# Optimization experiments

Measured on AMD Instinct MI355X. Metric: run time of the kernel, lower is better.

Reference implementation:

```python
import jax
import jax.numpy as jnp
from jax import lax
import numpy as np

D_MODEL = 1024
BATCH = 8
SEQ = 4096
DEPTH = 2

HEAD_DIM = 64
ROT_DIM = HEAD_DIM // 4
ROPE_THETA = 500000.0
NORM_EPS = 1e-6
NEG_INF = -1e30
ATTN_SCALE = HEAD_DIM ** -0.5
Q_CHUNK = 32

N_BRANCH = 3
BRANCH_HEADS = 8
BRANCH_WIDTH = BRANCH_HEADS * HEAD_DIM

DIL_PATTERNS = ((128, 1), (512, 4), (2048, 16))
N_GROUPS_A = len(DIL_PATTERNS)

IDX_HEADS = 8
IDX_DIM = 64
IDX_ROT = IDX_DIM // 4
IDX_TOPK_MAX = 256

MOBA_BLOCK = 256
MOBA_TOPK = 3

A_QKV_COLS = 3 * N_GROUPS_A * BRANCH_WIDTH
B_QKV_COLS = 3 * BRANCH_WIDTH
IDX_Q_COLS = IDX_HEADS * IDX_DIM
IDX_K_COLS = IDX_DIM
IDX_W_COLS = IDX_HEADS
C_QKV_COLS = 3 * BRANCH_WIDTH
SILU_GATE_COLS = N_BRANCH * BRANCH_WIDTH
MERGE_GATE_COLS = N_BRANCH * D_MODEL
IN_COLS = (A_QKV_COLS, B_QKV_COLS, IDX_Q_COLS, IDX_K_COLS, IDX_W_COLS,
           C_QKV_COLS, SILU_GATE_COLS, MERGE_GATE_COLS)
N_IN = sum(IN_COLS)
SPLIT_POINTS = tuple(int(c) for c in np.cumsum(IN_COLS)[:-1])


def rms_norm(x, g):
    xf = x.astype(jnp.float32)
    y = xf * lax.rsqrt(jnp.mean(xf * xf, axis=-1, keepdims=True) + NORM_EPS)
    return (y * g.astype(jnp.float32)).astype(x.dtype)


def rope_tables(positions, rot_dim):
    inv = ROPE_THETA ** (-jnp.arange(0, rot_dim, 2, dtype=jnp.float32) / rot_dim)
    ang = positions.astype(jnp.float32)[..., None] * inv
    return jnp.cos(ang)[:, :, None, :], jnp.sin(ang)[:, :, None, :]


def partial_rope(x, cos, sin):
    half = cos.shape[-1]
    xf = x.astype(jnp.float32)
    x1, x2, rest = xf[..., :half], xf[..., half:2 * half], xf[..., 2 * half:]
    out = jnp.concatenate([x1 * cos - x2 * sin, x2 * cos + x1 * sin, rest], axis=-1)
    return out.astype(x.dtype)


def banded_attention(q, k, v, band):
    N, n, dh = q.shape
    nb = -(-n // band)
    pad = nb * band - n
    qb = jnp.pad(q, ((0, 0), (0, pad), (0, 0))).reshape(N, nb, band, dh)
    kp = jnp.pad(k, ((0, 0), (band, pad), (0, 0)))
    vp = jnp.pad(v, ((0, 0), (band, pad), (0, 0)))

    def windows(t):
        return jnp.concatenate([t[:, :-band].reshape(N, nb, band, dh),
                                t[:, band:].reshape(N, nb, band, dh)], axis=2)

    kw, vw = windows(kp), windows(vp)
    s = jnp.einsum('nbqd,nbkd->nbqk', qb, kw, preferred_element_type=jnp.float32) * ATTN_SCALE
    i = jnp.arange(band)[:, None]
    j = jnp.arange(2 * band)[None, :]
    dist = i + band - j
    blk = jnp.arange(nb)[:, None, None]
    valid = (dist >= 0) & (dist <= band) & ((blk > 0) | (j >= band))
    s = jnp.where(valid, s, NEG_INF)
    m = jnp.max(s, axis=-1, keepdims=True)
    p = jnp.exp(s - m)
    den = jnp.sum(p, axis=-1, keepdims=True)
    o = jnp.einsum('nbqk,nbkd->nbqd', (p / den).astype(v.dtype), vw)
    lse = (m + jnp.log(den))[..., 0]
    return o.reshape(N, nb * band, dh)[:, :n], lse.reshape(N, nb * band)[:, :n]


def dilated_attention(q, k, v):
    B, S, _, dh = q.shape
    H = BRANCH_HEADS
    q = q.reshape(B, S, N_GROUPS_A, H, dh)
    k = k.reshape(B, S, N_GROUPS_A, H, dh)
    v = v.reshape(B, S, N_GROUPS_A, H, dh)
    outs, lses = [], []
    for g, (window, dil) in enumerate(DIL_PATTERNS):
        n = S // dil

        def fold(t):
            return t[:, :, g].reshape(B, n, dil, H, dh).transpose(0, 2, 3, 1, 4).reshape(B * dil * H, n, dh)

        o, lse = banded_attention(fold(q), fold(k), fold(v), window // dil)
        outs.append(o.reshape(B, dil, H, n, dh).transpose(0, 3, 1, 2, 4).reshape(B, S, H, dh))
        lses.append(lse.reshape(B, dil, H, n).transpose(0, 3, 1, 2).reshape(B, S, H))
    o = jnp.stack(outs, axis=2)
    wts = jax.nn.softmax(jnp.stack(lses, axis=2), axis=2)
    return jnp.einsum('bsgh,bsghd->bshd', wts.astype(o.dtype), o)


def dsa_attention(q, k, v, q_idx, k_idx, w_idx):
    B, S, H, dh = q.shape
    topk = min(IDX_TOPK_MAX, S // 4)
    b_i = jnp.arange(B)[:, None, None]
    s_pos = jnp.arange(S)
    k_idx32 = k_idx.astype(jnp.float32)

    def chunk(c):
        t0 = c * Q_CHUNK
        qc = lax.dynamic_slice_in_dim(q, t0, Q_CHUNK, axis=1)
        qi = lax.dynamic_slice_in_dim(q_idx, t0, Q_CHUNK, axis=1).astype(jnp.float32)
        wi = lax.dynamic_slice_in_dim(w_idx, t0, Q_CHUNK, axis=1).astype(jnp.float32)
        t = t0 + jnp.arange(Q_CHUNK)
        logits = jnp.einsum('bqhd,bsd->bqhs', qi, k_idx32) * (IDX_DIM ** -0.5)
        score = jnp.einsum('bqh,bqhs->bqs', wi * (IDX_HEADS ** -0.5), jax.nn.relu(logits))
        score = jnp.where(s_pos[None, None, :] <= t[None, :, None], score, NEG_INF)
        _, idx = lax.top_k(score, topk)
        ok = idx <= t[None, :, None]
        ks = k[b_i, idx]
        vs = v[b_i, idx]
        s = jnp.einsum('bqhd,bqkhd->bqhk', qc, ks, preferred_element_type=jnp.float32) * ATTN_SCALE
        s = jnp.where(ok[:, :, None, :], s, NEG_INF)
        p = jax.nn.softmax(s, axis=-1)
        return jnp.einsum('bqhk,bqkhd->bqhd', p.astype(v.dtype), vs)

    out = lax.map(chunk, jnp.arange(S // Q_CHUNK))
    return out.transpose(1, 0, 2, 3, 4).reshape(B, S, H, dh)


def moba_attention(q, k, v):
    B, S, H, dh = q.shape
    nblk = -(-S // MOBA_BLOCK)
    pad = nblk * MOBA_BLOCK - S
    kp = jnp.pad(k, ((0, 0), (0, pad), (0, 0), (0, 0)))
    vp = jnp.pad(v, ((0, 0), (0, pad), (0, 0), (0, 0)))
    kb = kp.reshape(B, nblk, MOBA_BLOCK, H, dh).transpose(0, 3, 1, 2, 4)
    vb = vp.reshape(B, nblk, MOBA_BLOCK, H, dh).transpose(0, 3, 1, 2, 4)
    kmean = jnp.mean(kb.astype(jnp.float32), axis=3)
    topb = min(MOBA_TOPK, nblk - 1)
    b_i = jnp.arange(B)[:, None, None, None]
    h_i = jnp.arange(H)[None, :, None, None]
    blk_ids = jnp.arange(nblk)
    in_blk = jnp.arange(MOBA_BLOCK)

    def chunk(c):
        t0 = c * Q_CHUNK
        qc = lax.dynamic_slice_in_dim(q, t0, Q_CHUNK, axis=1).transpose(0, 2, 1, 3)
        t = t0 + jnp.arange(Q_CHUNK)
        own = t0 // MOBA_BLOCK
        k_own = lax.dynamic_index_in_dim(kb, own, axis=2, keepdims=False)
        v_own = lax.dynamic_index_in_dim(vb, own, axis=2, keepdims=False)
        s_own = jnp.einsum('bhqd,bhkd->bhqk', qc, k_own, preferred_element_type=jnp.float32) * ATTN_SCALE
        causal = (own * MOBA_BLOCK + in_blk)[None, :] <= t[:, None]
        s_own = jnp.where(causal, s_own, NEG_INF)
        if topb > 0:
            gate = jnp.einsum('bhqd,bhnd->bhqn', qc.astype(jnp.float32), kmean)
            gate = jnp.where(blk_ids < own, gate, NEG_INF)
            _, bidx = lax.top_k(gate, topb)
            okb = bidx < own
            ks = kb[b_i, h_i, bidx]
            vs = vb[b_i, h_i, bidx]
            s_sel = jnp.einsum('bhqd,bhqnkd->bhqnk', qc, ks, preferred_element_type=jnp.float32) * ATTN_SCALE
            s_sel = jnp.where(okb[..., None], s_sel, NEG_INF).reshape(B, H, Q_CHUNK, topb * MOBA_BLOCK)
            p = jax.nn.softmax(jnp.concatenate([s_sel, s_own], axis=-1), axis=-1).astype(v.dtype)
            p_sel = p[..., :topb * MOBA_BLOCK].reshape(B, H, Q_CHUNK, topb, MOBA_BLOCK)
            p_own = p[..., topb * MOBA_BLOCK:]
            o = (jnp.einsum('bhqnk,bhqnkd->bhqd', p_sel, vs)
                 + jnp.einsum('bhqk,bhkd->bhqd', p_own, v_own))
        else:
            p_own = jax.nn.softmax(s_own, axis=-1).astype(v.dtype)
            o = jnp.einsum('bhqk,bhkd->bhqd', p_own, v_own)
        return o.transpose(0, 2, 1, 3)

    out = lax.map(chunk, jnp.arange(S // Q_CHUNK))
    return out.transpose(1, 0, 2, 3, 4).reshape(B, S, H, dh)


def hybrid_layer(x, cos, sin, cos_i, sin_i, norm_g, w_in, qk_g, w_br, w_out):
    B, S, _ = x.shape
    h = rms_norm(x, norm_g)
    proj = jnp.einsum('bsd,dc->bsc', h, w_in)
    a_qkv, b_qkv, q_idx, k_idx, w_idx, c_qkv, z, g = jnp.split(proj, SPLIT_POINTS, axis=-1)

    def heads(t, n_heads):
        t = t.reshape(B, S, 3, n_heads, HEAD_DIM)
        return t[:, :, 0], t[:, :, 1], t[:, :, 2]

    def prep_qk(q, k, mixer):
        q = partial_rope(rms_norm(q, qk_g[mixer, 0]), cos, sin)
        k = partial_rope(rms_norm(k, qk_g[mixer, 1]), cos, sin)
        return q, k

    qa, ka, va = heads(a_qkv, N_GROUPS_A * BRANCH_HEADS)
    qa, ka = prep_qk(qa, ka, 0)
    o_a = dilated_attention(qa, ka, va)

    qb, kb, vb = heads(b_qkv, BRANCH_HEADS)
    qb, kb = prep_qk(qb, kb, 1)
    q_idx = partial_rope(q_idx.reshape(B, S, IDX_HEADS, IDX_DIM), cos_i, sin_i)
    k_idx = partial_rope(k_idx[:, :, None, :], cos_i, sin_i)[:, :, 0]
    o_b = dsa_attention(qb, kb, vb, q_idx, k_idx, w_idx)

    qc, kc, vc = heads(c_qkv, BRANCH_HEADS)
    qc, kc = prep_qk(qc, kc, 2)
    o_c = moba_attention(qc, kc, vc)

    o = jnp.stack([o_a, o_b, o_c], axis=2).reshape(B, S, N_BRANCH, BRANCH_WIDTH)
    o = o * jax.nn.silu(z.reshape(B, S, N_BRANCH, BRANCH_WIDTH))
    y = jnp.einsum('bsnc,ncd->bsnd', o, w_br)
    gate = jax.nn.sigmoid(g.reshape(B, S, N_BRANCH, D_MODEL))
    merged = jnp.sum(gate * y, axis=2)
    return x + jnp.einsum('bsd,de->bse', merged, w_out)


def setup_inputs(seed: int = 0) -> dict:
    key = jax.random.key(seed)
    ks = jax.random.split(key, 7)
    x = jax.random.normal(ks[0], (BATCH, SEQ, D_MODEL), jnp.float32)
    offsets = jax.random.randint(ks[1], (BATCH, 1), 0, 2048, dtype=jnp.int32)
    positions = (offsets + jnp.arange(SEQ, dtype=jnp.int32)[None, :]).astype(jnp.int32)
    norm_g = 1.0 + 0.1 * jax.random.normal(ks[2], (DEPTH, D_MODEL), jnp.float32)
    w_in = jax.random.normal(ks[3], (DEPTH, D_MODEL, N_IN), jnp.float32) * (D_MODEL ** -0.5)
    qk_g = 1.0 + 0.1 * jax.random.normal(ks[4], (DEPTH, N_BRANCH, 2, HEAD_DIM), jnp.float32)
    w_br = jax.random.normal(ks[5], (DEPTH, N_BRANCH, BRANCH_WIDTH, D_MODEL), jnp.float32) * (BRANCH_WIDTH ** -0.5)
    w_out = jax.random.normal(ks[6], (DEPTH, D_MODEL, D_MODEL), jnp.float32) * (D_MODEL ** -0.5)
    return {'x': x, 'positions': positions, 'norm_g': norm_g, 'w_in': w_in,
            'qk_g': qk_g, 'w_br': w_br, 'w_out': w_out}


def reference(x, positions, norm_g, w_in, qk_g, w_br, w_out):
    cos, sin = rope_tables(positions, ROT_DIM)
    cos_i, sin_i = rope_tables(positions, IDX_ROT)
    for layer in range(DEPTH):
        x = hybrid_layer(x, cos, sin, cos_i, sin_i, norm_g[layer], w_in[layer],
                         qk_g[layer], w_br[layer], w_out[layer])
    return x
```

## Files before the change

kernel.hip:

```cpp
#include <hip/hip_runtime.h>
#include <hip/hip_cooperative_groups.h>
#include <cstdio>
#include <cstdint>
namespace cg = cooperative_groups;

typedef unsigned short bf16_t;
typedef short bf16x8 __attribute__((ext_vector_type(8)));
typedef short s16x4 __attribute__((ext_vector_type(4)));
typedef float f32x4 __attribute__((ext_vector_type(4)));
typedef float f32x16 __attribute__((ext_vector_type(16)));
typedef unsigned u32x4 __attribute__((ext_vector_type(4)));
typedef unsigned u32x2 __attribute__((ext_vector_type(2)));
#define DI __device__ __forceinline__

constexpr int S = 4096, DM = 1024, NB = 8, DEPTH = 2;
constexpr int NIN = 12872, NPAD = 13056;
constexpr int BG = 2, TG = BG * S, NGRP = NB / BG;
constexpr int NTHREADS = 512;
constexpr int SHM_BYTES = 131072;
constexpr float QSCALE = 0.125f * 1.4426950408889634f;
constexpr float LN2F = 0.6931471805599453f;
constexpr int SEL_CAP = 768;

constexpr size_t al256(size_t x) { return (x + 255) & ~(size_t)255; }
constexpr size_t OFF_WTIN = 0;
constexpr size_t OFF_WTBR = OFF_WTIN + al256((size_t)DEPTH * NPAD * DM * 2);
constexpr size_t OFF_WTOUT = OFF_WTBR + al256((size_t)DEPTH * 3 * DM * 512 * 2);
constexpr size_t OFF_CS = OFF_WTOUT + al256((size_t)DEPTH * DM * DM * 2);
constexpr size_t OFF_XB = OFF_CS + al256((size_t)NB * S * 8 * 8);
constexpr size_t OFF_SS = OFF_XB + al256((size_t)TG * DM * 2);
constexpr size_t OFF_QA = OFF_SS + al256((size_t)TG * 8 * 4);
constexpr size_t OFF_KA = OFF_QA + al256((size_t)TG * 1536 * 2);
constexpr size_t OFF_VA = OFF_KA + al256((size_t)TG * 1536 * 2);
constexpr size_t OFF_QB = OFF_VA + al256((size_t)TG * 1536 * 2);
constexpr size_t OFF_KB = OFF_QB + al256((size_t)TG * 512 * 2);
constexpr size_t OFF_VB = OFF_KB + al256((size_t)TG * 512 * 2);
constexpr size_t OFF_QC = OFF_VB + al256((size_t)TG * 512 * 2);
constexpr size_t OFF_KC = OFF_QC + al256((size_t)TG * 512 * 2);
constexpr size_t OFF_VC = OFF_KC + al256((size_t)TG * 512 * 2);
constexpr size_t OFF_IQ = OFF_VC + al256((size_t)TG * 512 * 2);
constexpr size_t OFF_IK = OFF_IQ + al256((size_t)TG * 512 * 2);
constexpr size_t OFF_IW = OFF_IK + al256((size_t)TG * 64 * 2);
constexpr size_t OFF_SZ = OFF_IW + al256((size_t)TG * 8 * 4);
constexpr size_t OFF_SG = OFF_SZ + al256((size_t)TG * 1536 * 2);
constexpr size_t OFF_OA = OFF_SG + al256((size_t)TG * 3072 * 2);
constexpr size_t OFF_LSE = OFF_OA + al256((size_t)3 * TG * 512 * 2);
constexpr size_t OFF_MASK = OFF_LSE + al256((size_t)3 * TG * 8 * 4);
constexpr size_t OFF_KM = OFF_MASK + al256((size_t)BG * S * (S / 8));
constexpr size_t OFF_MF = OFF_KM + al256((size_t)BG * 8 * 16 * 64 * 2 * 2);
constexpr size_t OFF_MB = OFF_MF + al256((size_t)TG * DM * 4);
constexpr size_t OFF_BAR = OFF_MB + al256((size_t)TG * DM * 2);
constexpr size_t WS_NEED = OFF_BAR + 256;

struct Params {
    const float* x; const int* pos; const float* norm_g; const float* w_in; const float* qk_g; const float* w_br; const float* w_out;
    float* out; char* ws; int dupmask; int pad_;
};

DI int ltid() { int t = threadIdx.x; asm volatile("" : "+v"(t)); return t; }
DI unsigned cvt_pk_bf16(float lo, float hi) { unsigned r; asm volatile("v_cvt_pk_bf16_f32 %0, %1, %2" : "=v"(r) : "v"(lo), "v"(hi)); return r; }
DI bf16_t f2bf(float x) { return (bf16_t)(cvt_pk_bf16(x, 0.f) & 0xffffu); }
DI float bf2f(bf16_t v) { return __uint_as_float(((unsigned)v) << 16); }
DI float fexp2(float x) { return __builtin_amdgcn_exp2f(x); }
DI float shx(float v, int mask) { const int l = ltid() & 63; return __int_as_float(__builtin_amdgcn_ds_bpermute((l ^ mask) << 2, __float_as_int(v))); }
DI float wave_sum(float v) { for (int o = 32; o > 0; o >>= 1) v += shx(v, o); return v; }
DI int f2sort(float f) { int i = __float_as_int(f); return i ^ ((i >> 31) & 0x7fffffff); }
DI float sort2f(int i) { return __int_as_float(i ^ ((i >> 31) & 0x7fffffff)); }
#define MFMA32(a, b, c) __builtin_amdgcn_mfma_f32_32x32x16_bf16((a), (b), (c), 0, 0, 0)
#define MFMA16(a, b, c) __builtin_amdgcn_mfma_f32_16x16x32_bf16((a), (b), (c), 0, 0, 0)

DI void grid_barrier(unsigned* cnt, unsigned& target, unsigned G) {
    __syncthreads();
    target += G;
    if (threadIdx.x == 0) {
        __threadfence();
        __hip_atomic_fetch_add(cnt, 1u, __ATOMIC_RELAXED, __HIP_MEMORY_SCOPE_AGENT);
        while (__hip_atomic_load(cnt, __ATOMIC_RELAXED, __HIP_MEMORY_SCOPE_AGENT) < target) __builtin_amdgcn_s_sleep(2);
        __threadfence();
    }
    __syncthreads();
}

DI int src_col_of_group(int hg) { return hg <= 104 ? hg * 64 : (hg <= 200 ? 6728 + (hg - 105) * 64 : 6720); }

DI void convert_tile(const float* src, int ld_src, int k0, int n_src0, int n_valid, const float* kscale, bf16_t* dst, int ld_dst, int n_dst0, float* tl  ) {
    const int tid = ltid();
    __syncthreads();
#pragma unroll
    for (int i = 0; i < 8; ++i) {
        int e = tid + i * 512, kk = e >> 6, nn = e & 63;
        float v = 0.f;
        if (nn < n_valid) { v = src[(size_t)(k0 + kk) * ld_src + n_src0 + nn]; if (kscale) v *= kscale[k0 + kk]; }
        tl[kk * 65 + nn] = v;
    }
    __syncthreads();
#pragma unroll
    for (int i = 0; i < 4; ++i) {
        int e = tid + i * 512, nn = e >> 5, kp = (e & 31) * 2;
        unsigned w = cvt_pk_bf16(tl[kp * 65 + nn], tl[(kp + 1) * 65 + nn]);
        *(unsigned*)(dst + (size_t)(n_dst0 + nn) * ld_dst + k0 + kp) = w;
    }
}

DI void xprep_tokens(const float* xsrc  , bf16_t* xb, float* ss, int tok_begin, int tok_end) {
    const int lane = ltid() & 63, wid = ltid() >> 6;
    for (int t = tok_begin + wid; t < tok_end; t += 8) {
        const float* xr = xsrc + (size_t)t * DM;
        float sum = 0.f;
#pragma unroll
        for (int i = 0; i < 4; ++i) {
            f32x4 v = *(const f32x4*)(xr + i * 256 + lane * 4);
            sum += v[0] * v[0] + v[1] * v[1] + v[2] * v[2] + v[3] * v[3];
            u32x2 w; w[0] = cvt_pk_bf16(v[0], v[1]); w[1] = cvt_pk_bf16(v[2], v[3]);
            *(u32x2*)(xb + (size_t)t * DM + i * 256 + lane * 4) = w;
        }
        sum = wave_sum(sum);
        if (lane < 8) ss[(size_t)t * 8 + lane] = lane == 0 ? sum : 0.f;
    }
}

DI void phase_prep(const Params& p, char* shm) {
    char* ws = p.ws;
    const int G = gridDim.x, bid = blockIdx.x, tid = ltid();
    float2* cs = (float2*)(ws + OFF_CS);
    for (int e = bid * NTHREADS + tid; e < NB * S * 8; e += G * NTHREADS) {
        int i = e & 7, t = e >> 3;
        float inv = powf(500000.0f, -(float)(2 * i) / 16.0f);
        float ang = (float)p.pos[t] * inv;
        double rev = (double)ang * 0.15915494309189535;
        rev -= floor(rev);
        float rf = (float)rev;
        cs[e] = make_float2(__builtin_amdgcn_cosf(rf), __builtin_amdgcn_sinf(rf));
    }
    float* tl = (float*)shm;
    const int n_in_tiles = DEPTH * 16 * 204, n_br_tiles = DEPTH * 3 * 8 * 16, n_out_tiles = DEPTH * 16 * 16;
    for (int it = bid; it < n_in_tiles + n_br_tiles + n_out_tiles; it += G) {
        if (it < n_in_tiles) {
            int l = it / (16 * 204), r = it % (16 * 204), hg = r / 16, kt = r % 16;
            int nvalid = hg <= 200 ? 64 : (hg == 201 ? 8 : 0);
            convert_tile(p.w_in + (size_t)l * DM * NIN, NIN, kt * 64, src_col_of_group(hg), nvalid, p.norm_g + l * DM,
                         (bf16_t*)(ws + OFF_WTIN) + (size_t)l * NPAD * DM, DM, hg * 64, tl);
        } else if (it < n_in_tiles + n_br_tiles) {
            int r = it - n_in_tiles; int ln = r / 128, q = r % 128, kt = q / 16, nt = q % 16;
            convert_tile(p.w_br + (size_t)ln * 512 * DM, DM, kt * 64, nt * 64, 64, nullptr, (bf16_t*)(ws + OFF_WTBR) + (size_t)ln * DM * 512, 512, nt * 64, tl);
        } else {
            int r = it - n_in_tiles - n_br_tiles; int l = r / 256, q = r % 256, kt = q / 16, nt = q % 16;
            convert_tile(p.w_out + (size_t)l * DM * DM, DM, kt * 64, nt * 64, 64, nullptr, (bf16_t*)(ws + OFF_WTOUT) + (size_t)l * DM * DM, DM, nt * 64, tl);
        }
    }
    int per = (TG + G - 1) / G;
    int tb = bid * per, te = tb + per < TG ? tb + per : TG;
    xprep_tokens(p.x, (bf16_t*)(ws + OFF_XB), (float*)(ws + OFF_SS), tb, te);
}

constexpr int BM = 256, BK = 64, HALF = 128, NXCD = 8, WGM = 8, HT = HALF * BK;
DI int lds_byte(int r, int c) { int st = (r >> 4) * 2 + (c >> 5), rr = r & 15, cc = c & 31, ob = rr * 64 + cc * 2; return st * 1024 + (ob ^ (((ob >> 9) & 1) << 5)); }
DI void stage_rc(int b, int& R, int& C) { int st = b / 1024, sb = b % 1024, swz = sb ^ (((sb >> 9) & 1) << 5); R = (st >> 1) * 16 + swz / 64; C = (st & 1) * 32 + (swz % 64) / 2; }

#define SA(b, h) (shm + ((b) * 2 + (h)) * HT)
#define SB(b, h) (shm + (4 + (b) * 2 + (h)) * HT)
DI void glds16(const void* sbase, unsigned voff, unsigned lds_dst) {
    unsigned keep;
    asm volatile("s_mov_b32 %0, m0\n\ts_mov_b32 m0, %3\n\ts_nop 0\n\tglobal_load_lds_dwordx4 %1, %2\n\ts_mov_b32 m0, %0"
                 : "=&s"(keep) : "v"(voff), "s"(sbase), "s"(lds_dst) : "memory");
}
#define STAGE(P, BASE, LD, br, kt, VOFF) do { const bf16_t* _gp = (BASE) + (size_t)(br) * (LD) + (size_t)(kt) * BK; \
    const unsigned _l0 = (unsigned)(size_t)(P) + wbase16; \
    glds16(_gp, VOFF[0], _l0); glds16(_gp, VOFF[1], _l0 + 8192u); } while (0)
#define LDA(dst, b, h) _Pragma("unroll") for (int m = 0; m < 4; ++m) _Pragma("unroll") for (int k = 0; k < 2; ++k) \
    dst[m][k] = *reinterpret_cast<const bf16x8*>((char*)SA(b, h) + lds_byte(wr * 64 + m * 16 + fr, k * 32 + fq * 8))
#define LDB(dst, b, h) _Pragma("unroll") for (int n = 0; n < 2; ++n) _Pragma("unroll") for (int k = 0; k < 2; ++k) \
    dst[n][k] = *reinterpret_cast<const bf16x8*>((char*)SB(b, h) + lds_byte(wc * 32 + n * 16 + fr, k * 32 + fq * 8))
#define MMA(ai, bj, At, Bt_) do { __builtin_amdgcn_s_setprio(1); \
    _Pragma("unroll") for (int m = 0; m < 4; ++m) _Pragma("unroll") for (int n = 0; n < 2; ++n) _Pragma("unroll") for (int k = 0; k < 2; ++k) \
      acc[ai][bj][m][n] = MFMA16(At[m][k], Bt_[n][k], acc[ai][bj][m][n]); \
    __builtin_amdgcn_s_setprio(0); } while (0)
#define WAIT_V(n) asm volatile("s_waitcnt vmcnt(" #n ")" ::: "memory")
#define WAIT_L(n) asm volatile("s_waitcnt lgkmcnt(" #n ")" ::: "memory")
#define BAR __builtin_amdgcn_s_barrier()
#define SCHED __builtin_amdgcn_sched_barrier(0)

DI int fold_tok(int rho, int sh) { const int b = rho >> 12, rb = rho & (S - 1); return (b << 12) + (((rb & ((S >> sh) - 1)) << sh) + (rb >> (12 - sh))); }
template <bool FOLD, class Epi>
DI void gemm_phase(const bf16_t* __restrict__ Abase, int lda, size_t a_sub, int M, const bf16_t* __restrict__ Bbase, int ldb, size_t b_sub, int N, int K, int nsub,
                   Epi& epi, __attribute__((address_space(3))) bf16_t* shm) {
    const int nM = M / BM, nN = N / BM, nwg = nM * nN;
    const int wid = ltid() >> 6, lane = ltid() & 63, wr = wid >> 2, wc = wid & 3, fr = lane & 15, fq = lane >> 4;
    const int nt = K / BK;
    unsigned voffA[2], voffB0[2], voffB1[2];
    const unsigned wbase16 = __builtin_amdgcn_readfirstlane((ltid() & ~63u) * 16u);
    int strR[2], strC[2];
#pragma unroll
    for (int i = 0; i < 2; ++i) { stage_rc(ltid() * 16 + i * 8192, strR[i], strC[i]); voffA[i] = (unsigned)(strR[i] * lda + strC[i]) * 2u; }
    for (int L = blockIdx.x; L < nwg; L += gridDim.x) {
        int wgid = L;
        { int q = nwg / NXCD, r = nwg % NXCD, xcd = wgid % NXCD, off = wgid / NXCD; wgid = (xcd < r ? xcd * (q + 1) : r * (q + 1) + (xcd - r) * q) + off; }
        const int nig = WGM * nN, gid = wgid / nig, fm = gid * WGM, gsz = min(nM - fm, WGM);
        const int pm = fm + ((wgid % nig) % gsz), pn = (wgid % nig) / gsz, brow = pm * BM, bcol = pn * BM;
        {
            const int sh = (FOLD && pm < 18) ? 2 * ((pm % 6) >> 1) : 0;
#pragma unroll
            for (int i = 0; i < 2; ++i) {
                voffB0[i] = (unsigned)(fold_tok(bcol + strR[i], sh) * ldb + strC[i]) * 2u;
                voffB1[i] = (unsigned)(fold_tok(bcol + HALF + strR[i], sh) * ldb + strC[i]) * 2u;
            }
        }
        for (int sub = 0; sub < nsub; ++sub) {
            const bf16_t* A = Abase + (size_t)sub * a_sub;
            const bf16_t* Bt = Bbase + (size_t)sub * b_sub;
            f32x4 acc[2][2][4][2] = {};
            bf16x8 At[4][2], B0[2][2], B1[2][2];
            STAGE(SB(0, 0), Bt, ldb, 0, 0, voffB0); STAGE(SA(0, 0), A, lda, brow, 0, voffA);
            STAGE(SB(0, 1), Bt, ldb, 0, 0, voffB1); STAGE(SA(0, 1), A, lda, brow + HALF, 0, voffA);
            if (wr == 1) BAR;
            WAIT_V(4); BAR;
            STAGE(SB(1, 0), Bt, ldb, 0, 1, voffB0); STAGE(SA(1, 0), A, lda, brow, 1, voffA); STAGE(SB(1, 1), Bt, ldb, 0, 1, voffB1);
            WAIT_V(6); BAR;
            for (int t = 0; t < nt - 2; t += 2) {
                LDB(B0, 0, 0); SCHED; LDA(At, 0, 0); STAGE(SA(1, 1), A, lda, brow + HALF, t + 1, voffA);
                WAIT_L(8); BAR; WAIT_L(0); MMA(0, 0, At, B0); BAR; SCHED;
                LDB(B1, 0, 1); STAGE(SB(0, 0), Bt, ldb, 0, t + 2, voffB0);
                BAR; WAIT_L(0); MMA(0, 1, At, B1); BAR;
                LDA(At, 0, 1); STAGE(SA(0, 0), A, lda, brow, t + 2, voffA);
                BAR; WAIT_L(0); MMA(1, 0, At, B0); BAR; SCHED;
                STAGE(SB(0, 1), Bt, ldb, 0, t + 2, voffB1);
                WAIT_V(6); BAR; MMA(1, 1, At, B1); BAR;
                LDB(B0, 1, 0); SCHED; LDA(At, 1, 0); STAGE(SA(0, 1), A, lda, brow + HALF, t + 2, voffA);
                WAIT_L(8); BAR; WAIT_L(0); MMA(0, 0, At, B0); BAR; SCHED;
                LDB(B1, 1, 1); STAGE(SB(1, 0), Bt, ldb, 0, t + 3, voffB0);
                BAR; WAIT_L(0); MMA(0, 1, At, B1); BAR;
                LDA(At, 1, 1); STAGE(SA(1, 0), A, lda, brow, t + 3, voffA);
                BAR; WAIT_L(0); MMA(1, 0, At, B0); BAR; SCHED;
                STAGE(SB(1, 1), Bt, ldb, 0, t + 3, voffB1);
                WAIT_V(6); BAR; MMA(1, 1, At, B1); BAR;
            }
            { LDB(B0, 0, 0); LDA(At, 0, 0); STAGE(SA(1, 1), A, lda, brow + HALF, nt - 1, voffA);
              BAR; WAIT_L(0); MMA(0, 0, At, B0); BAR;
              LDB(B1, 0, 1); BAR; WAIT_L(0); MMA(0, 1, At, B1); BAR;
              LDA(At, 0, 1); WAIT_V(4); BAR; WAIT_L(0); MMA(1, 0, At, B0); MMA(1, 1, At, B1); BAR; }
            { LDB(B0, 1, 0); LDA(At, 1, 0); WAIT_V(2); BAR; WAIT_L(0); MMA(0, 0, At, B0); BAR;
              LDB(B1, 1, 1); WAIT_V(0); BAR; WAIT_L(0); MMA(0, 1, At, B1); BAR;
              LDA(At, 1, 1); BAR; WAIT_L(0); MMA(1, 0, At, B0); MMA(1, 1, At, B1); BAR; }
            if (wr == 0) BAR;
            { int t2 = ltid();
              const int wid2 = t2 >> 6, lane2 = t2 & 63;
              epi(acc, brow, bcol, sub, wid2 >> 2, wid2 & 3, lane2 & 15, lane2 >> 4); }
        }
    }
}

struct EpiIn {
    const Params* p; int layer; int gtok0;
    DI void operator()(const f32x4 (&acc)[2][2][4][2], int brow, int bcol, int sub, int wr, int wc, int fr, int fq) const {
        char* ws = p->ws;
        const float* ss = (const float*)(ws + OFF_SS);
        const float2* cs = (const float2*)(ws + OFF_CS);
        const int lane = ltid() & 63;
#pragma unroll
        for (int bj = 0; bj < 2; ++bj)
#pragma unroll
            for (int n = 0; n < 2; ++n) {
                const int rho = bcol + bj * 128 + wc * 32 + n * 16 + fr;
                const int pm_ = brow >> 8;
                const int shf = pm_ < 18 ? 2 * ((pm_ % 6) >> 1) : 0;
                const int tl = fold_tok(rho, shf);
                const f32x4 s0 = *(const f32x4*)(ss + (size_t)tl * 8), s1 = *(const f32x4*)(ss + (size_t)tl * 8 + 4);
                const float rstd = rsqrtf((s0[0] + s0[1] + s0[2] + s0[3] + s1[0] + s1[1] + s1[2] + s1[3]) * (1.0f / DM) + 1e-6f);
                const int bl = tl >> 12, s = tl & (S - 1), rb = rho & (S - 1);
                const int tg = gtok0 + tl;
#pragma unroll
                for (int ai = 0; ai < 2; ++ai) {
                    const int hg = (brow + ai * 128 + wr * 64) >> 6;
                    float v[16];
#pragma unroll
                    for (int m = 0; m < 4; ++m)
#pragma unroll
                        for (int j = 0; j < 4; ++j) v[m * 4 + j] = acc[ai][bj][m][n][j] * rstd;
                    int kind;
                    int mixer = 0, isk = 0, hh = 0, H = 8; size_t qoff = 0, koff = 0, voff = 0;
                    if (hg < 72) { mixer = 0; H = 24; qoff = OFF_QA; koff = OFF_KA; voff = OFF_VA; kind = hg < 48 ? 0 : 1; isk = hg >= 24; hh = hg % 24; }
                    else if (hg < 96) { mixer = 1; qoff = OFF_QB; koff = OFF_KB; voff = OFF_VB; kind = hg < 88 ? 0 : 1; isk = hg >= 80; hh = (hg - 72) & 7; }
                    else if (hg < 105) { kind = 2; isk = hg == 104; hh = hg - 96; }
                    else if (hg < 129) { mixer = 2; qoff = OFF_QC; koff = OFF_KC; voff = OFF_VC; kind = hg < 121 ? 0 : 1; isk = hg >= 113; hh = (hg - 105) & 7; }
                    else if (hg < 153) kind = 3;
                    else if (hg < 201) kind = 4;
                    else kind = hg == 201 ? 5 : 6;

                    if (kind == 0 || kind == 2) {
                        if (kind == 0) {
                            float sq = 0.f;
#pragma unroll
                            for (int i = 0; i < 16; ++i) sq += v[i] * v[i];
                            sq += shx(sq, 16); sq += shx(sq, 32);
                            const float rn = rsqrtf(sq * (1.0f / 64) + 1e-6f);
                            const float* gq = p->qk_g + ((size_t)(layer * 3 + mixer) * 2 + isk) * 64;
#pragma unroll
                            for (int m = 0; m < 4; ++m) {
                                const f32x4 g4 = *(const f32x4*)(gq + m * 16 + fq * 4);
#pragma unroll
                                for (int j = 0; j < 4; ++j) v[m * 4 + j] *= rn * g4[j];
                            }
                        }
                        {
                            const int ib = (fq & 1) * 4;
                            const f32x4 c01 = *(const f32x4*)(cs + (size_t)tg * 8 + ib), c23 = *(const f32x4*)(cs + (size_t)tg * 8 + ib + 2);
                            const float cj[4] = {c01[0], c01[2], c23[0], c23[2]}, sj[4] = {c01[1], c01[3], c23[1], c23[3]};
#pragma unroll
                            for (int j = 0; j < 4; ++j) {
                                const float mine = v[j], other = shx(mine, 32);
                                v[j] = fq < 2 ? mine * cj[j] - other * sj[j] : mine * cj[j] + other * sj[j];
                            }
                        }
                        bf16_t* dst;
                        if (kind == 0) {
                            const float sc = isk ? 1.0f : QSCALE;
#pragma unroll
                            for (int i = 0; i < 16; ++i) v[i] *= sc;
                            if (isk) dst = (bf16_t*)(ws + koff) + ((size_t)(bl * H + hh) * 128 + (rb >> 5)) * 2048 + (size_t)(rb & 31) * 8;
                            else dst = (bf16_t*)(ws + qoff) + ((size_t)(bl * H + hh) * S + rb) * 64;
                        } else {
                            dst = isk ? (bf16_t*)(ws + OFF_IK) + (size_t)tl * 64 : (bf16_t*)(ws + OFF_IQ) + ((size_t)(bl * 8 + hh) * S + s) * 64;
                        }
                        const bool kfrag = kind == 0 && isk;
#pragma unroll
                        for (int m = 0; m < 4; ++m) {
                            u32x2 w; w[0] = cvt_pk_bf16(v[m * 4], v[m * 4 + 1]); w[1] = cvt_pk_bf16(v[m * 4 + 2], v[m * 4 + 3]);
                            if (kfrag) *(u32x2*)(dst + (m * 64 + (fq >> 1) * 32) * 8 + (fq & 1) * 4) = w;
                            else *(u32x2*)(dst + m * 16 + fq * 4) = w;
                        }
                    } else if (kind == 1) {
                        const int k5 = rb & 31;
                        bf16_t* dst = (bf16_t*)(ws + voff) + ((size_t)(bl * H + hh) * 128 + (rb >> 5)) * 2048 + ((k5 >> 4) * 64 + ((k5 >> 2) & 1) * 32) * 8 + ((k5 >> 3) & 1) * 4 + (k5 & 3);
#pragma unroll
                        for (int m = 0; m < 4; ++m)
#pragma unroll
                            for (int j = 0; j < 4; ++j) dst[((m >> 1) * 128 + (m & 1) * 16 + fq * 4 + j) * 8] = f2bf(v[m * 4 + j]);
                    } else if (kind == 3 || kind == 4) {
                        bf16_t* dst = kind == 3 ? (bf16_t*)(ws + OFF_SZ) + (size_t)tl * 1536 + (hg - 129) * 64 : (bf16_t*)(ws + OFF_SG) + (size_t)tl * 3072 + (hg - 153) * 64;
#pragma unroll
                        for (int i = 0; i < 16; ++i) { const float sg = 1.0f / (1.0f + __expf(-v[i])); v[i] = kind == 3 ? v[i] * sg : sg; }
#pragma unroll
                        for (int m = 0; m < 4; ++m) {
                            u32x2 w; w[0] = cvt_pk_bf16(v[m * 4], v[m * 4 + 1]); w[1] = cvt_pk_bf16(v[m * 4 + 2], v[m * 4 + 3]);
                            *(u32x2*)(dst + m * 16 + fq * 4) = w;
                        }
                    } else if (kind == 5) {
                        if (fq < 2) { f32x4 o = {v[0], v[1], v[2], v[3]}; *(f32x4*)((float*)(ws + OFF_IW) + (size_t)tl * 8 + fq * 4) = o; }
                    }
                }
            }
        (void)lane; (void)sub;
    }
};

struct EpiBr {
    const Params* p;
    DI void operator()(const f32x4 (&acc)[2][2][4][2], int brow, int bcol, int sub, int wr, int wc, int fr, int fq) const {
        char* ws = p->ws;
        const bf16_t* sg = (const bf16_t*)(ws + OFF_SG);
        float* mf = (float*)(ws + OFF_MF);
        bf16_t* mb = (bf16_t*)(ws + OFF_MB);
#pragma unroll
        for (int bj = 0; bj < 2; ++bj)
#pragma unroll
            for (int n = 0; n < 2; ++n) {
                const int tl = bcol + bj * 128 + wc * 32 + n * 16 + fr;
#pragma unroll
                for (int ai = 0; ai < 2; ++ai)
#pragma unroll
                    for (int m = 0; m < 4; ++m) {
                        const int e = brow + ai * 128 + wr * 64 + m * 16 + fq * 4;
                        const u32x2 gw = *(const u32x2*)(sg + (size_t)tl * 3072 + sub * 1024 + e);
                        f32x4 g4 = {__uint_as_float(gw[0] << 16), __uint_as_float(gw[0] & 0xffff0000u), __uint_as_float(gw[1] << 16), __uint_as_float(gw[1] & 0xffff0000u)};
                        f32x4 r = acc[ai][bj][m][n] * g4;
                        float* mp = mf + (size_t)tl * DM + e;
                        if (sub > 0) r += *(const f32x4*)mp;
                        if (sub < 2) *(f32x4*)mp = r;
                        else { u32x2 w; w[0] = cvt_pk_bf16(r[0], r[1]); w[1] = cvt_pk_bf16(r[2], r[3]); *(u32x2*)(mb + (size_t)tl * DM + e) = w; }
                    }
                asm volatile("" ::: "memory");
            }
    }
};

struct EpiOut {
    const Params* p; int layer; int gtok0; bool st;
    DI void operator()(const f32x4 (&acc)[2][2][4][2], int brow, int bcol, int sub, int wr, int wc, int fr, int fq) const {
        char* ws = p->ws;
        const float* xin = layer == 0 ? p->x : p->out;
        bf16_t* xb = (bf16_t*)(ws + OFF_XB);
        float* ss = (float*)(ws + OFF_SS);
#pragma unroll
        for (int bj = 0; bj < 2; ++bj)
#pragma unroll
            for (int n = 0; n < 2; ++n) {
                const int tl = bcol + bj * 128 + wc * 32 + n * 16 + fr;
                const size_t tg = (size_t)gtok0 + tl;
                float sq = 0.f;
#pragma unroll
                for (int ai = 0; ai < 2; ++ai)
#pragma unroll
                    for (int m = 0; m < 4; ++m) {
                        const int e = brow + ai * 128 + wr * 64 + m * 16 + fq * 4;
                        f32x4 r = *(const f32x4*)(xin + tg * DM + e) + acc[ai][bj][m][n];
                        if (st) *(f32x4*)(p->out + tg * DM + e) = r;
                        if (layer == 0 && st) {
                            sq += r[0] * r[0] + r[1] * r[1] + r[2] * r[2] + r[3] * r[3];
                            u32x2 w; w[0] = cvt_pk_bf16(r[0], r[1]); w[1] = cvt_pk_bf16(r[2], r[3]);
                            *(u32x2*)(xb + (size_t)tl * DM + e) = w;
                        }
                    }
                if (layer == 0 && st) {
                    sq += shx(sq, 16); sq += shx(sq, 32);
                    if (fq == 0) ss[(size_t)tl * 8 + (brow >> 8) * 2 + wr] = sq;
                }
            }
        (void)sub;
    }
};

DI void select_chunk(const Params& p, int bl, int c, char* shm) {
    char* ws = p.ws;
    const bf16_t* IQ = (const bf16_t*)(ws + OFF_IQ);
    const bf16_t* IK = (const bf16_t*)(ws + OFF_IK);
    const float* IW = (const float*)(ws + OFF_IW);
    unsigned* hist = (unsigned*)shm; unsigned* bits = (unsigned*)(shm + 16384);
    int* ctl = (int*)(shm + 24576); int* cnt = ctl, *mn = ctl + 16, *mx = ctl + 32, *bsel = ctl + 48, *needp = ctl + 64;
    u32x2* list = (u32x2*)(shm + 32768);
    const int tid = ltid(), lane = tid & 63, w = tid >> 6, q = lane & 15, g = lane >> 4;
    const int t0 = c * 16, tq = t0 + q;
    __syncthreads();
    for (int i = tid; i < 16 * 256 + 16 * 128; i += NTHREADS) hist[i] = 0;
    if (tid < 16) { cnt[tid] = 0; mn[tid] = 0x7fffffff; mx[tid] = (int)0x80000000; }
    bf16x8 qf[8][2]; float wq[8];
#pragma unroll
    for (int hd = 0; hd < 8; ++hd) {
        const bf16_t* qp = IQ + ((size_t)(bl * 8 + hd) * S + tq) * 64 + g * 8;
        qf[hd][0] = *(const bf16x8*)qp; qf[hd][1] = *(const bf16x8*)(qp + 32);
        wq[hd] = IW[(size_t)(bl * S + tq) * 8 + hd];
    }
    auto score = [&](int kt) -> f32x4 {
        const bf16_t* kp = IK + ((size_t)bl * S + kt * 16 + q) * 64 + g * 8;
        const bf16x8 k0 = *(const bf16x8*)kp, k1 = *(const bf16x8*)(kp + 32);
        f32x4 sc = {0.f, 0.f, 0.f, 0.f};
#pragma unroll
        for (int hd = 0; hd < 8; ++hd) {
            f32x4 a = {0.f, 0.f, 0.f, 0.f};
            a = MFMA16(k0, qf[hd][0], a); a = MFMA16(k1, qf[hd][1], a);
#pragma unroll
            for (int j = 0; j < 4; ++j) sc[j] += wq[hd] * fmaxf(a[j], 0.f);
        }
        return sc;
    };
    __syncthreads();
    {
        float lo = 3.0e38f, hi = -3.0e38f;
        for (int kt = w; kt <= c; kt += 8) {
            const f32x4 sc = score(kt);
#pragma unroll
            for (int j = 0; j < 4; ++j) if (kt * 16 + 4 * g + j <= tq) { lo = fminf(lo, sc[j]); hi = fmaxf(hi, sc[j]); }
        }
        lo = fminf(lo, shx(lo, 16)); lo = fminf(lo, shx(lo, 32));
        hi = fmaxf(hi, shx(hi, 16)); hi = fmaxf(hi, shx(hi, 32));
        if (g == 0) { atomicMin(&mn[q], f2sort(lo)); atomicMax(&mx[q], f2sort(hi)); }
    }
    __syncthreads();
    const float rlo = sort2f(mn[q]), rhi = sort2f(mx[q]);
    const float rscale = rhi > rlo ? 256.0f / (rhi - rlo) : 0.f;
    for (int kt = w; kt <= c; kt += 8) {
        const f32x4 sc = score(kt);
#pragma unroll
        for (int j = 0; j < 4; ++j) if (kt * 16 + 4 * g + j <= tq) {
            int b = (int)((sc[j] - rlo) * rscale); b = b > 255 ? 255 : (b < 0 ? 0 : b);
            atomicAdd(&hist[q * 256 + b], 1u);
        }
    }
    __syncthreads();
    {
        const int row = tid >> 5, i = tid & 31;
        unsigned c8[8]; unsigned tot = 0;
#pragma unroll
        for (int k = 0; k < 8; ++k) { c8[k] = hist[row * 256 + i * 8 + k]; tot += c8[k]; }
        unsigned above = 0;
        {
            unsigned run = tot;
#pragma unroll
            for (int o = 1; o < 32; o <<= 1) { const int l_ = tid & 63; unsigned v = (unsigned)__builtin_amdgcn_ds_bpermute(((l_ + o) & 63) << 2, (int)run); if (i + o < 32) run += v; }
            above = run - tot;
        }
        const int trow = t0 + row; const unsigned need = trow + 1 < 256 ? trow + 1 : 256;
        if (above < need && above + tot >= need) {
            unsigned a = above;
#pragma unroll
            for (int k = 7; k >= 0; --k) { if (a < need && a + c8[k] >= need) { bsel[row] = i * 8 + k; needp[row] = (int)(need - a); } a += c8[k]; }
        }
    }
    __syncthreads();
    const int bstar = bsel[q];
    for (int kt = w; kt <= c; kt += 8) {
        const f32x4 sc = score(kt);
        unsigned nib = 0;
#pragma unroll
        for (int j = 0; j < 4; ++j) if (kt * 16 + 4 * g + j <= tq) {
            int b = (int)((sc[j] - rlo) * rscale); b = b > 255 ? 255 : (b < 0 ? 0 : b);
            if (b > bstar) nib |= 1u << j;
            else if (b == bstar) { int pos = atomicAdd(&cnt[q], 1); if (pos < SEL_CAP) { u32x2 e; e[0] = (unsigned)f2sort(sc[j]) ^ 0x80000000u; e[1] = kt * 16 + 4 * g + j; list[q * SEL_CAP + pos] = e; } }
        }
        if (nib) atomicOr(&bits[q * 128 + (kt >> 1)], nib << ((kt & 1) * 16 + 4 * g));
    }
    __syncthreads();
    {
        const int row = tid >> 5, i = tid & 31;
        int n = cnt[row]; n = n < SEL_CAP ? n : SEL_CAP;
        const int need = needp[row];
        for (int a = i; a < n; a += 32) {
            const u32x2 ea = list[row * SEL_CAP + a];
            int rank = 0;
            for (int b = 0; b < n; ++b) { const u32x2 eb = list[row * SEL_CAP + b]; rank += (eb[0] > ea[0]) || (eb[0] == ea[0] && eb[1] < ea[1]); }
            if (rank < need) atomicOr(&bits[row * 128 + (ea[1] >> 5)], 1u << (ea[1] & 31));
        }
    }
    __syncthreads();
    unsigned* mask = (unsigned*)(ws + OFF_MASK) + ((size_t)bl * S + t0) * 128;
    for (int i = tid; i < 16 * 128; i += NTHREADS) mask[i] = bits[i];
}

DI void kmean_item(const Params& p, int bl, int h, int n, char* shm) {
    char* ws = p.ws;
    const bf16_t* K = (const bf16_t*)(ws + OFF_KC) + ((size_t)(bl * 8 + h) * 128 + n * 8) * 2048;
    float* red = (float*)shm;
    const int tid = ltid(), d = tid & 63, part = tid >> 6;
    float s = 0.f;
    for (int k = 0; k < 32; ++k) s += bf2f(K[(size_t)part * 2048 + ((d >> 4) * 64 + ((d >> 3) & 1) * 32 + k) * 8 + (d & 7)]);
    __syncthreads();
    red[part * 64 + d] = s;
    __syncthreads();
    if (tid < 64) {
        float t = 0.f;
        for (int k = 0; k < 8; ++k) t += red[k * 64 + tid];
        t *= (1.0f / 256);
        bf16_t hi = f2bf(t); bf16_t lo = f2bf(t - bf2f(hi));
        bf16_t* km = (bf16_t*)(ws + OFF_KM) + (((size_t)(bl * 8 + h) * 16 + n) * 2) * 64;
        km[tid] = hi; km[64 + tid] = lo;
    }
}

struct AttnAcc { f32x16 o0, o1; float m, l; };
DI void attn_init(AttnAcc& a) {
#pragma unroll
    for (int i = 0; i < 16; ++i) { a.o0[i] = 0.f; a.o1[i] = 0.f; }
    a.m = -1.0e30f; a.l = 0.f;
}
struct KVFrag { bf16x8 k[4]; bf16x8 v[2][2]; };
DI void kv_load(KVFrag& f, const bf16_t* Kt, const bf16_t* Vt, int lane) {
#pragma unroll
    for (int kk = 0; kk < 4; ++kk) f.k[kk] = *(const bf16x8*)(Kt + (kk * 64 + lane) * 8);
#pragma unroll
    for (int db = 0; db < 2; ++db)
#pragma unroll
        for (int u = 0; u < 2; ++u) f.v[db][u] = *(const bf16x8*)(Vt + ((db * 2 + u) * 64 + lane) * 8);
}
DI void attn_step(AttnAcc& a, const KVFrag& f, const bf16x8 (&qf)[4], unsigned vm) {
    f32x16 st;
#pragma unroll
    for (int i = 0; i < 16; ++i) st[i] = 0.f;
#pragma unroll
    for (int kk = 0; kk < 4; ++kk) st = MFMA32(f.k[kk], qf[kk], st);
    float mx = st[0];
#pragma unroll
    for (int i = 1; i < 16; ++i) mx = fmaxf(mx, st[i]);
    mx = fmaxf(mx, shx(mx, 32));
    const float mn = fmaxf(a.m, mx);
    const float alpha = fexp2(a.m - mn);
    a.m = mn;
    float pv[16]; float ps = 0.f;
#pragma unroll
    for (int i = 0; i < 16; ++i) { float e = fexp2(st[i] - mn); e = (vm >> i) & 1u ? e : 0.f; pv[i] = e; ps += e; }
    a.l = a.l * alpha + ps;
#pragma unroll
    for (int i = 0; i < 16; ++i) { a.o0[i] *= alpha; a.o1[i] *= alpha; }
    u32x4 p0, p1;
#pragma unroll
    for (int i = 0; i < 4; ++i) { p0[i] = cvt_pk_bf16(pv[2 * i], pv[2 * i + 1]); p1[i] = cvt_pk_bf16(pv[8 + 2 * i], pv[8 + 2 * i + 1]); }
    const bf16x8 pf0 = __builtin_bit_cast(bf16x8, p0), pf1 = __builtin_bit_cast(bf16x8, p1);
    a.o0 = MFMA32(f.v[0][0], pf0, a.o0); a.o0 = MFMA32(f.v[0][1], pf1, a.o0);
    a.o1 = MFMA32(f.v[1][0], pf0, a.o1); a.o1 = MFMA32(f.v[1][1], pf1, a.o1);
}
DI void load_q(bf16x8 (&qf)[4], const bf16_t* Qrow, int h) {
#pragma unroll
    for (int kk = 0; kk < 4; ++kk) qf[kk] = *(const bf16x8*)(Qrow + kk * 16 + h * 8);
}
DI int koff(int i, int h) { return 8 * (i >> 2) + 4 * h + (i & 3); }

DI void attn_a_item(const Params& p, int bl, int hh, int rb) {
    char* ws = p.ws;
    const int lane = ltid() & 63, w = ltid() >> 6, r = lane & 31, h = lane >> 5;
    const int g = hh >> 3, sh = 2 * g, n = S >> sh;
    const int row0 = rb * 256 + w * 32;
    const int rr = row0 / n, m0 = row0 % n;
    const bf16_t* Q = (const bf16_t*)(ws + OFF_QA) + (size_t)(bl * 24 + hh) * S * 64;
    const bf16_t* K = (const bf16_t*)(ws + OFF_KA) + (size_t)(bl * 24 + hh) * S * 64;
    const bf16_t* Vt = (const bf16_t*)(ws + OFF_VA) + (size_t)(bl * 24 + hh) * 64 * S;
    bf16x8 qf[4]; load_q(qf, Q + (size_t)(row0 + r) * 64, h);
    AttnAcc a; attn_init(a);
    const int kfirst = m0 >= 128 ? 0 : (128 - m0) / 32;
    const int tile0 = (rr * n + m0 - 128) / 32 + 0;
    KVFrag f; kv_load(f, K + (size_t)(tile0 + kfirst) * 2048, Vt + (size_t)(tile0 + kfirst) * 2048, lane);
    for (int k = kfirst; k < 5; ++k) {
        KVFrag fn; const int kn = k + 1 < 5 ? k + 1 : k;
        kv_load(fn, K + (size_t)(tile0 + kn) * 2048, Vt + (size_t)(tile0 + kn) * 2048, lane);
        const int mk0 = m0 - 128 + 32 * k;
        unsigned vm = 0xffffu;
        if (k == 0 || k == 4) {
            vm = 0;
#pragma unroll
            for (int i = 0; i < 16; ++i) { const int d = (m0 + r) - (mk0 + koff(i, h)); if (d >= 0 && d <= 128) vm |= 1u << i; }
        }
        attn_step(a, f, qf, vm);
        f = fn;
    }
    const float l = a.l + shx(a.l, 32);
    const float inv = 1.0f / l;
    const int s = ((m0 + r) << sh) + rr;
    const size_t tl = (size_t)bl * S + s;
    bf16_t* o = (bf16_t*)(ws + OFF_OA) + ((size_t)g * TG + tl) * 512 + (hh & 7) * 64;
#pragma unroll
    for (int q4 = 0; q4 < 4; ++q4) {
        u32x2 w0, w1;
        w0[0] = cvt_pk_bf16(a.o0[q4 * 4] * inv, a.o0[q4 * 4 + 1] * inv); w0[1] = cvt_pk_bf16(a.o0[q4 * 4 + 2] * inv, a.o0[q4 * 4 + 3] * inv);
        w1[0] = cvt_pk_bf16(a.o1[q4 * 4] * inv, a.o1[q4 * 4 + 1] * inv); w1[1] = cvt_pk_bf16(a.o1[q4 * 4 + 2] * inv, a.o1[q4 * 4 + 3] * inv);
        *(u32x2*)(o + 8 * q4 + 4 * h) = w0; *(u32x2*)(o + 32 + 8 * q4 + 4 * h) = w1;
    }
    if (h == 0) ((float*)(ws + OFF_LSE))[((size_t)g * TG + tl) * 8 + (hh & 7)] = (a.m + __log2f(l)) * LN2F;
}

DI void attn_store_gated(const Params& p, const AttnAcc& a, size_t tl, int col0, int h, bool st) {
    const float l = a.l + shx(a.l, 32);
    const float inv = 1.0f / l;
    bf16_t* z = (bf16_t*)(p.ws + OFF_SZ) + tl * 1536 + col0;
#pragma unroll
    for (int q4 = 0; q4 < 4; ++q4) {
#pragma unroll
        for (int db = 0; db < 2; ++db) {
            bf16_t* zp = z + db * 32 + 8 * q4 + 4 * h;
            const u32x2 zw = *(const u32x2*)zp;
            const float z0 = __uint_as_float(zw[0] << 16), z1 = __uint_as_float(zw[0] & 0xffff0000u), z2 = __uint_as_float(zw[1] << 16), z3 = __uint_as_float(zw[1] & 0xffff0000u);
            const f32x16& o = db ? a.o1 : a.o0;
            u32x2 wv; wv[0] = cvt_pk_bf16(o[q4 * 4] * inv * z0, o[q4 * 4 + 1] * inv * z1); wv[1] = cvt_pk_bf16(o[q4 * 4 + 2] * inv * z2, o[q4 * 4 + 3] * inv * z3);
            if (st) *(u32x2*)zp = wv;
        }
    }
}

DI void attn_b_item(const Params& p, int bl, int hd, int qb, bool st) {
    char* ws = p.ws;
    const int lane = ltid() & 63, w = ltid() >> 6, r = lane & 31, h = lane >> 5;
    const int q0 = qb * 256 + w * 32;
    const bf16_t* Q = (const bf16_t*)(ws + OFF_QB) + (size_t)(bl * 8 + hd) * S * 64;
    const bf16_t* K = (const bf16_t*)(ws + OFF_KB) + (size_t)(bl * 8 + hd) * S * 64;
    const bf16_t* Vt = (const bf16_t*)(ws + OFF_VB) + (size_t)(bl * 8 + hd) * 64 * S;
    const unsigned* mrow = (const unsigned*)(ws + OFF_MASK) + ((size_t)bl * S + q0 + r) * 128;
    bf16x8 qf[4]; load_q(qf, Q + (size_t)(q0 + r) * 64, h);
    AttnAcc a; attn_init(a);
    const int nkt = q0 / 32 + 1;
    KVFrag f; kv_load(f, K, Vt, lane);
    unsigned mw = mrow[0];
    for (int kt = 0; kt < nkt; ++kt) {
        KVFrag fn; unsigned mwn = 0;
        const int ktn = kt + 1 < nkt ? kt + 1 : kt;
        kv_load(fn, K + (size_t)ktn * 2048, Vt + (size_t)ktn * 2048, lane); mwn = mrow[ktn];
        const unsigned ws4 = mw >> (4 * h);
        const unsigned vm = (ws4 & 0xfu) | ((ws4 >> 4) & 0xf0u) | ((ws4 >> 8) & 0xf00u) | ((ws4 >> 12) & 0xf000u);
        attn_step(a, f, qf, vm);
        f = fn; mw = mwn;
    }
    attn_store_gated(p, a, (size_t)bl * S + q0 + r, 512 + hd * 64, h, st);
}

DI void attn_c_item(const Params& p, int bl, int hd, int qb, bool st) {
    char* ws = p.ws;
    const int lane = ltid() & 63, w = ltid() >> 6, r = lane & 31, h = lane >> 5;
    const int q0 = qb * 256 + w * 32, own = qb;
    const bf16_t* Q = (const bf16_t*)(ws + OFF_QC) + (size_t)(bl * 8 + hd) * S * 64;
    const bf16_t* K = (const bf16_t*)(ws + OFF_KC) + (size_t)(bl * 8 + hd) * S * 64;
    const bf16_t* Vt = (const bf16_t*)(ws + OFF_VC) + (size_t)(bl * 8 + hd) * 64 * S;
    bf16x8 qf[4]; load_q(qf, Q + (size_t)(q0 + r) * 64, h);
    unsigned sel = 0;
    if (own > 0) {
        const bf16_t* km = (const bf16_t*)(ws + OFF_KM) + (((size_t)(bl * 8 + hd) * 16 + (r & 15)) * 2) * 64;
        f32x16 gt;
#pragma unroll
        for (int i = 0; i < 16; ++i) gt[i] = 0.f;
#pragma unroll
        for (int kk = 0; kk < 4; ++kk) {
            bf16x8 ahi = *(const bf16x8*)(km + kk * 16 + h * 8), alo = *(const bf16x8*)(km + 64 + kk * 16 + h * 8);
            if (r >= 16) { ahi = (bf16x8){0, 0, 0, 0, 0, 0, 0, 0}; alo = ahi; }
            gt = MFMA32(ahi, qf[kk], gt); gt = MFMA32(alo, qf[kk], gt);
        }
        float gl[16];
#pragma unroll
        for (int i = 0; i < 8; ++i) {
            const float mine = gt[i], oth = shx(mine, 32);
            const int blk_mine = 8 * (i >> 2) + 4 * h + (i & 3), blk_oth = 8 * (i >> 2) + 4 * (1 - h) + (i & 3);
            (void)blk_mine; (void)blk_oth;
            gl[8 * (i >> 2) + (i & 3)] = h == 0 ? mine : oth;
            gl[8 * (i >> 2) + 4 + (i & 3)] = h == 0 ? oth : mine;
        }
#pragma unroll
        for (int pick = 0; pick < 3; ++pick) {
            float best = -3.0e38f; int bi = -1;
#pragma unroll
            for (int nb = 0; nb < 16; ++nb) { const bool ok = nb < own && !((sel >> nb) & 1u); if (ok && gl[nb] > best) { best = gl[nb]; bi = nb; } }
            if (bi >= 0) sel |= 1u << bi;
        }
    }
    AttnAcc a; attn_init(a);
    unsigned vis = 0;
    for (int nb = 0; nb < own; ++nb) if (__ballot((sel >> nb) & 1u) != 0ull) vis |= 1u << nb;
    const int ndiag = q0 / 32;
    int cb = vis ? __builtin_ctz(vis) : own, ct = cb * 8;
    unsigned rem = vis ? (vis & (vis - 1)) : 0u;
    KVFrag f; kv_load(f, K + (size_t)ct * 2048, Vt + (size_t)ct * 2048, lane);
    while (true) {
        int nb2 = cb, nt2 = ct + 1; unsigned rem2 = rem; bool last = false;
        if (cb < own) { if ((nt2 & 7) == 0) { if (rem2) { nb2 = __builtin_ctz(rem2); rem2 &= rem2 - 1; } else nb2 = own; nt2 = nb2 * 8; } }
        else if (nt2 > ndiag) { last = true; nt2 = ct; }
        KVFrag fn; kv_load(fn, K + (size_t)nt2 * 2048, Vt + (size_t)nt2 * 2048, lane);
        unsigned vm;
        if (cb < own) vm = ((sel >> cb) & 1u) ? 0xffffu : 0u;
        else if (ct == ndiag) {
            vm = 0;
#pragma unroll
            for (int i = 0; i < 16; ++i) if (koff(i, h) <= r) vm |= 1u << i;
        } else vm = 0xffffu;
        attn_step(a, f, qf, vm);
        if (last) break;
        f = fn; cb = nb2; ct = nt2; rem = rem2;
    }
    attn_store_gated(p, a, (size_t)bl * S + q0 + r, 1024 + hd * 64, h, st);
}

DI void merge_a_item(const Params& p, int item, bool st) {
    char* ws = p.ws;
    const int tid = ltid();
    const bf16_t* oa = (const bf16_t*)(ws + OFF_OA);
    const float* lse = (const float*)(ws + OFF_LSE);
    bf16_t* sz = (bf16_t*)(ws + OFF_SZ);
    for (int it = 0; it < 8; ++it) {
        const size_t tl = (size_t)item * 64 + it * 8 + (tid >> 6);
        const int c8 = (tid & 63) * 8, hd = c8 >> 6;
        const float l0 = lse[(0 * (size_t)TG + tl) * 8 + hd], l1 = lse[(1 * (size_t)TG + tl) * 8 + hd], l2 = lse[(2 * (size_t)TG + tl) * 8 + hd];
        const float mx = fmaxf(l0, fmaxf(l1, l2));
        float w0 = __expf(l0 - mx), w1 = __expf(l1 - mx), w2 = __expf(l2 - mx);
        const float inv = 1.0f / (w0 + w1 + w2); w0 *= inv; w1 *= inv; w2 *= inv;
        const u32x4 a0 = *(const u32x4*)(oa + (0 * (size_t)TG + tl) * 512 + c8), a1 = *(const u32x4*)(oa + (1 * (size_t)TG + tl) * 512 + c8), a2 = *(const u32x4*)(oa + (2 * (size_t)TG + tl) * 512 + c8);
        const u32x4 zz = *(const u32x4*)(sz + tl * 1536 + c8);
        u32x4 res;
#pragma unroll
        for (int k = 0; k < 4; ++k) {
            const float lo = (w0 * __uint_as_float(a0[k] << 16) + w1 * __uint_as_float(a1[k] << 16) + w2 * __uint_as_float(a2[k] << 16)) * __uint_as_float(zz[k] << 16);
            const float hi = (w0 * __uint_as_float(a0[k] & 0xffff0000u) + w1 * __uint_as_float(a1[k] & 0xffff0000u) + w2 * __uint_as_float(a2[k] & 0xffff0000u)) * __uint_as_float(zz[k] & 0xffff0000u);
            res[k] = cvt_pk_bf16(lo, hi);
        }
        if (st) *(u32x4*)(sz + tl * 1536 + c8) = res;
    }
}

DI int snake_item(int round, int G, int bid) { return (round & 1) ? round * G + (G - 1 - bid) : round * G + bid; }

__global__ void __launch_bounds__(NTHREADS) fwd_megakernel(Params p) {
    __shared__ __attribute__((aligned(16))) char shm_raw[SHM_BYTES];
    cg::grid_group grid = cg::this_grid();
    char* ws = p.ws;
    const int G = gridDim.x, bid = blockIdx.x;
    __attribute__((address_space(3))) bf16_t* shm_g = (__attribute__((address_space(3))) bf16_t*)shm_raw;

    unsigned* barcnt = (unsigned*)(ws + OFF_BAR);
    unsigned bartarget = 0;
    if (bid == 0 && threadIdx.x == 0) __hip_atomic_store(barcnt, 0u, __ATOMIC_RELAXED, __HIP_MEMORY_SCOPE_AGENT);
    phase_prep(p, shm_raw);
    grid.sync();

#define LAUNDER() do { asm volatile("" : "+s"(p.ws)); asm volatile("" : "+s"(p.out)); asm volatile("" : "+s"(p.x)); ws = p.ws; } while (0)
    for (int grp = 0; grp < NGRP; ++grp) {
        const int gtok0 = grp * TG;
        for (int layer = 0; layer < DEPTH; ++layer) {
            LAUNDER();
            for (int rep = 0; rep <= (p.dupmask & 1); ++rep) {
                EpiIn epi{&p, layer, gtok0};
                gemm_phase<true>((const bf16_t*)(ws + OFF_WTIN) + (size_t)layer * NPAD * DM, DM, 0, NPAD, (const bf16_t*)(ws + OFF_XB), DM, 0, TG, DM, 1, epi, shm_g);
            }
            grid_barrier(barcnt, bartarget, (unsigned)G);
            LAUNDER();
            for (int rep = 0; rep <= ((p.dupmask >> 1) & 1); ++rep) {
                const int nsel = BG * 256;
                for (int rnd = 0;; ++rnd) {
                    const int it = snake_item(rnd, G, bid);
                    if (rnd * G >= nsel) break;
                    if (it < nsel) select_chunk(p, it % BG, 255 - it / BG, shm_raw);
                }
                for (int it = bid; it < BG * 24 * 16; it += G) attn_a_item(p, it / (24 * 16), (it / 16) % 24, it % 16);
                for (int it = bid; it < BG * 8 * 16; it += G) kmean_item(p, it / 128, (it / 16) & 7, it & 15, shm_raw);
            }
            grid_barrier(barcnt, bartarget, (unsigned)G);
            LAUNDER();
            for (int rep = ((p.dupmask >> 2) & 1); rep >= 0; --rep) {
                const bool st = rep == 0;
                const int nbc = 2 * BG * 8 * 16;
                for (int rnd = 0;; ++rnd) {
                    const int it = snake_item(rnd, G, bid);
                    if (rnd * G >= nbc) break;
                    if (it < nbc) {
                        const int qb = 15 - it / (2 * BG * 8), sub = it % (2 * BG * 8), typ = sub / (BG * 8), bl = (sub / 8) % BG, hd = sub & 7;
                        if (typ == 0) attn_b_item(p, bl, hd, qb, st); else attn_c_item(p, bl, hd, qb, st);
                    }
                }
                for (int it = bid; it < TG / 64; it += G) merge_a_item(p, it, st);
            }
            grid_barrier(barcnt, bartarget, (unsigned)G);
            LAUNDER();
            for (int rep = 0; rep <= ((p.dupmask >> 3) & 1); ++rep) {
                EpiBr epi{&p};
                gemm_phase<false>((const bf16_t*)(ws + OFF_WTBR) + (size_t)layer * 3 * DM * 512, 512, (size_t)DM * 512, DM, (const bf16_t*)(ws + OFF_SZ), 1536, 512, TG, 512, 3, epi, shm_g);
            }
            grid_barrier(barcnt, bartarget, (unsigned)G);
            LAUNDER();
            for (int rep = ((p.dupmask >> 4) & 1); rep >= 0; --rep) {
                EpiOut epi{&p, layer, gtok0, rep == 0};
                gemm_phase<false>((const bf16_t*)(ws + OFF_WTOUT) + (size_t)layer * DM * DM, DM, 0, DM, (const bf16_t*)(ws + OFF_MB), DM, 0, TG, DM, 1, epi, shm_g);
                if (layer == DEPTH - 1 && grp + 1 < NGRP) {
                    __syncthreads();
                    int per = (TG + G - 1) / G; int tb = bid * per, te = tb + per < TG ? tb + per : TG;
                    xprep_tokens(p.x + (size_t)(grp + 1) * TG * DM, (bf16_t*)(ws + OFF_XB), (float*)(ws + OFF_SS), tb, te);
                }
            }
            grid_barrier(barcnt, bartarget, (unsigned)G);
        }
    }
}

extern "C" void kernel_launch(void* const* d_in, const int* in_sizes, int n_in, void* d_out, int out_size, void* d_ws, size_t ws_size, hipStream_t stream) {
    static int grid_blocks = 0;
    if (!grid_blocks) {
        int dev = 0, cus = 0, per_cu = 0;
        hipGetDevice(&dev);
        hipDeviceGetAttribute(&cus, hipDeviceAttributeMultiprocessorCount, dev);
        hipOccupancyMaxActiveBlocksPerMultiprocessor(&per_cu, fwd_megakernel, NTHREADS, 0);
        if (per_cu > 1) per_cu = 1;
        grid_blocks = cus * per_cu;
    }
    if (ws_size < WS_NEED) { fprintf(stderr, "workspace too small: %zu < %zu\n", ws_size, (size_t)WS_NEED); return; }
#ifndef DUPMASK
#define DUPMASK 0
#endif
    Params p{};
    p.dupmask = DUPMASK; p.pad_ = 0;
    p.x = (const float*)d_in[0]; p.pos = (const int*)d_in[1]; p.norm_g = (const float*)d_in[2]; p.w_in = (const float*)d_in[3];
    p.qk_g = (const float*)d_in[4]; p.w_br = (const float*)d_in[5]; p.w_out = (const float*)d_in[6];
    p.out = (float*)d_out; p.ws = (char*)d_ws;
    void* args[] = {&p};
    hipError_t e = hipLaunchCooperativeKernel((void*)fwd_megakernel, dim3(grid_blocks), dim3(NTHREADS), args, 0, stream);
    if (e != hipSuccess) fprintf(stderr, "cooperative launch failed: %s (grid %d)\n", hipGetErrorString(e), grid_blocks);
}
```

Baseline: 6.943 ms.

## Reorder loops layer-outer, double batch group, overlay workspace, drop online-softmax max

Processes all token groups per layer (layer-outer) with a batch group of 4 instead of 2, and converts only one layer's w_in at a time, reconverting it between layers. Workspace buffers are overlaid so the larger group fits. Attention replaces the running-max online softmax with a fixed upper bound computed from the q norm and the k gain, which removes the per-step max and rescale work but risks overflow or underflow if the bound is loose. Index selection scoring is software-pipelined with prefetched K loads. An unused LDS-staged B/C attention path is added.

```diff
diff --git a/kernel.hip b/kernel.hip
--- a/kernel.hip
+++ b/kernel.hip
@@ -3,6 +3,7 @@
 #include <cstdio>
 #include <cstdint>
 namespace cg = cooperative_groups;
+#define ATTN_LDS 0
 
 typedef unsigned short bf16_t;
 typedef short bf16x8 __attribute__((ext_vector_type(8)));
@@ -15,7 +16,7 @@
 
 constexpr int S = 4096, DM = 1024, NB = 8, DEPTH = 2;
 constexpr int NIN = 12872, NPAD = 13056;
-constexpr int BG = 2, TG = BG * S, NGRP = NB / BG;
+constexpr int BG = 4, TG = BG * S, NGRP = NB / BG;
 constexpr int NTHREADS = 512;
 constexpr int SHM_BYTES = 131072;
 constexpr float QSCALE = 0.125f * 1.4426950408889634f;
@@ -24,14 +25,17 @@
 
 constexpr size_t al256(size_t x) { return (x + 255) & ~(size_t)255; }
 constexpr size_t OFF_WTIN = 0;
-constexpr size_t OFF_WTBR = OFF_WTIN + al256((size_t)DEPTH * NPAD * DM * 2);
+constexpr size_t OFF_WTBR = OFF_WTIN + al256((size_t)NPAD * DM * 2);
 constexpr size_t OFF_WTOUT = OFF_WTBR + al256((size_t)DEPTH * 3 * DM * 512 * 2);
 constexpr size_t OFF_CS = OFF_WTOUT + al256((size_t)DEPTH * DM * DM * 2);
 constexpr size_t OFF_XB = OFF_CS + al256((size_t)NB * S * 8 * 8);
-constexpr size_t OFF_SS = OFF_XB + al256((size_t)TG * DM * 2);
+constexpr size_t OFF_OA = OFF_XB;
+constexpr size_t OFF_SS = OFF_XB + al256((size_t)3 * TG * 512 * 2);
 constexpr size_t OFF_QA = OFF_SS + al256((size_t)TG * 8 * 4);
 constexpr size_t OFF_KA = OFF_QA + al256((size_t)TG * 1536 * 2);
 constexpr size_t OFF_VA = OFF_KA + al256((size_t)TG * 1536 * 2);
+constexpr size_t OFF_MF = OFF_QA;
+constexpr size_t OFF_MB = OFF_VA;
 constexpr size_t OFF_QB = OFF_VA + al256((size_t)TG * 1536 * 2);
 constexpr size_t OFF_KB = OFF_QB + al256((size_t)TG * 512 * 2);
 constexpr size_t OFF_VB = OFF_KB + al256((size_t)TG * 512 * 2);
@@ -43,13 +47,11 @@
 constexpr size_t OFF_IW = OFF_IK + al256((size_t)TG * 64 * 2);
 constexpr size_t OFF_SZ = OFF_IW + al256((size_t)TG * 8 * 4);
 constexpr size_t OFF_SG = OFF_SZ + al256((size_t)TG * 1536 * 2);
-constexpr size_t OFF_OA = OFF_SG + al256((size_t)TG * 3072 * 2);
-constexpr size_t OFF_LSE = OFF_OA + al256((size_t)3 * TG * 512 * 2);
+constexpr size_t OFF_LSE = OFF_SG + al256((size_t)TG * 3072 * 2);
 constexpr size_t OFF_MASK = OFF_LSE + al256((size_t)3 * TG * 8 * 4);
 constexpr size_t OFF_KM = OFF_MASK + al256((size_t)BG * S * (S / 8));
-constexpr size_t OFF_MF = OFF_KM + al256((size_t)BG * 8 * 16 * 64 * 2 * 2);
-constexpr size_t OFF_MB = OFF_MF + al256((size_t)TG * DM * 4);
-constexpr size_t OFF_BAR = OFF_MB + al256((size_t)TG * DM * 2);
+static_assert((size_t)TG * DM * 4 <= (size_t)2 * TG * 1536 * 2 && (size_t)TG * DM * 2 <= (size_t)TG * 1536 * 2, "overlay sizes");
+constexpr size_t OFF_BAR = OFF_KM + al256((size_t)BG * 8 * 16 * 64 * 2 * 2);
 constexpr size_t WS_NEED = OFF_BAR + 256;
 
 struct Params {
@@ -119,6 +121,11 @@
     }
 }
 
+DI void convert_win_tile(const Params& p, int l, int it, float* tl) {
+    const int hg = it / 16, kt = it % 16;
+    const int nvalid = hg <= 200 ? 64 : (hg == 201 ? 8 : 0);
+    convert_tile(p.w_in + (size_t)l * DM * NIN, NIN, kt * 64, src_col_of_group(hg), nvalid, p.norm_g + l * DM, (bf16_t*)(p.ws + OFF_WTIN), DM, hg * 64, tl);
+}
 DI void phase_prep(const Params& p, char* shm) {
     char* ws = p.ws;
     const int G = gridDim.x, bid = blockIdx.x, tid = ltid();
@@ -133,13 +140,10 @@
         cs[e] = make_float2(__builtin_amdgcn_cosf(rf), __builtin_amdgcn_sinf(rf));
     }
     float* tl = (float*)shm;
-    const int n_in_tiles = DEPTH * 16 * 204, n_br_tiles = DEPTH * 3 * 8 * 16, n_out_tiles = DEPTH * 16 * 16;
+    const int n_in_tiles = 16 * 204, n_br_tiles = DEPTH * 3 * 8 * 16, n_out_tiles = DEPTH * 16 * 16;
     for (int it = bid; it < n_in_tiles + n_br_tiles + n_out_tiles; it += G) {
         if (it < n_in_tiles) {
-            int l = it / (16 * 204), r = it % (16 * 204), hg = r / 16, kt = r % 16;
-            int nvalid = hg <= 200 ? 64 : (hg == 201 ? 8 : 0);
-            convert_tile(p.w_in + (size_t)l * DM * NIN, NIN, kt * 64, src_col_of_group(hg), nvalid, p.norm_g + l * DM,
-                         (bf16_t*)(ws + OFF_WTIN) + (size_t)l * NPAD * DM, DM, hg * 64, tl);
+            convert_win_tile(p, 0, it, tl);
         } else if (it < n_in_tiles + n_br_tiles) {
             int r = it - n_in_tiles; int ln = r / 128, q = r % 128, kt = q / 16, nt = q % 16;
             convert_tile(p.w_br + (size_t)ln * 512 * DM, DM, kt * 64, nt * 64, 64, nullptr, (bf16_t*)(ws + OFF_WTBR) + (size_t)ln * DM * 512, 512, nt * 64, tl);
@@ -189,9 +193,8 @@
     const int nt = K / BK;
     unsigned voffA[2], voffB0[2], voffB1[2];
     const unsigned wbase16 = __builtin_amdgcn_readfirstlane((ltid() & ~63u) * 16u);
-    int strR[2], strC[2];
-#pragma unroll
-    for (int i = 0; i < 2; ++i) { stage_rc(ltid() * 16 + i * 8192, strR[i], strC[i]); voffA[i] = (unsigned)(strR[i] * lda + strC[i]) * 2u; }
+#pragma unroll
+    for (int i = 0; i < 2; ++i) { int r_, c_; stage_rc(ltid() * 16 + i * 8192, r_, c_); voffA[i] = (unsigned)(r_ * lda + c_) * 2u; }
     for (int L = blockIdx.x; L < nwg; L += gridDim.x) {
         int wgid = L;
         { int q = nwg / NXCD, r = nwg % NXCD, xcd = wgid % NXCD, off = wgid / NXCD; wgid = (xcd < r ? xcd * (q + 1) : r * (q + 1) + (xcd - r) * q) + off; }
@@ -199,10 +202,12 @@
         const int pm = fm + ((wgid % nig) % gsz), pn = (wgid % nig) / gsz, brow = pm * BM, bcol = pn * BM;
         {
             const int sh = (FOLD && pm < 18) ? 2 * ((pm % 6) >> 1) : 0;
+            const int t_ = ltid();
 #pragma unroll
             for (int i = 0; i < 2; ++i) {
-                voffB0[i] = (unsigned)(fold_tok(bcol + strR[i], sh) * ldb + strC[i]) * 2u;
-                voffB1[i] = (unsigned)(fold_tok(bcol + HALF + strR[i], sh) * ldb + strC[i]) * 2u;
+                int r_, c_; stage_rc(t_ * 16 + i * 8192, r_, c_);
+                voffB0[i] = (unsigned)(fold_tok(bcol + r_, sh) * ldb + c_) * 2u;
+                voffB1[i] = (unsigned)(fold_tok(bcol + HALF + r_, sh) * ldb + c_) * 2u;
             }
         }
         for (int sub = 0; sub < nsub; ++sub) {
@@ -404,16 +409,7 @@
                         const int e = brow + ai * 128 + wr * 64 + m * 16 + fq * 4;
                         f32x4 r = *(const f32x4*)(xin + tg * DM + e) + acc[ai][bj][m][n];
                         if (st) *(f32x4*)(p->out + tg * DM + e) = r;
-                        if (layer == 0 && st) {
-                            sq += r[0] * r[0] + r[1] * r[1] + r[2] * r[2] + r[3] * r[3];
-                            u32x2 w; w[0] = cvt_pk_bf16(r[0], r[1]); w[1] = cvt_pk_bf16(r[2], r[3]);
-                            *(u32x2*)(xb + (size_t)tl * DM + e) = w;
-                        }
                     }
-                if (layer == 0 && st) {
-                    sq += shx(sq, 16); sq += shx(sq, 32);
-                    if (fq == 0) ss[(size_t)tl * 8 + (brow >> 8) * 2 + wr] = sq;
-                }
             }
         (void)sub;
     }
@@ -439,9 +435,11 @@
         qf[hd][0] = *(const bf16x8*)qp; qf[hd][1] = *(const bf16x8*)(qp + 32);
         wq[hd] = IW[(size_t)(bl * S + tq) * 8 + hd];
     }
-    auto score = [&](int kt) -> f32x4 {
+    auto loadk = [&](int kt, bf16x8& k0, bf16x8& k1) {
         const bf16_t* kp = IK + ((size_t)bl * S + kt * 16 + q) * 64 + g * 8;
-        const bf16x8 k0 = *(const bf16x8*)kp, k1 = *(const bf16x8*)(kp + 32);
+        k0 = *(const bf16x8*)kp; k1 = *(const bf16x8*)(kp + 32);
+    };
+    auto compute = [&](const bf16x8& k0, const bf16x8& k1) -> f32x4 {
         f32x4 sc = {0.f, 0.f, 0.f, 0.f};
 #pragma unroll
         for (int hd = 0; hd < 8; ++hd) {
@@ -452,14 +450,20 @@
         }
         return sc;
     };
+#define SEL_PASS(BODY) do { \
+        bf16x8 ka0, ka1, kb0, kb1; int kt = w; \
+        if (kt <= c) loadk(kt, ka0, ka1); \
+        if (kt + 8 <= c) loadk(kt + 8, kb0, kb1); \
+        for (; kt <= c; kt += 16) { \
+            { const f32x4 sc = compute(ka0, ka1); if (kt + 16 <= c) loadk(kt + 16, ka0, ka1); const int ktc = kt; BODY } \
+            if (kt + 8 <= c) { const f32x4 sc = compute(kb0, kb1); if (kt + 24 <= c) loadk(kt + 24, kb0, kb1); const int ktc = kt + 8; BODY } \
+        } } while (0)
     __syncthreads();
     {
         float lo = 3.0e38f, hi = -3.0e38f;
-        for (int kt = w; kt <= c; kt += 8) {
-            const f32x4 sc = score(kt);
-#pragma unroll
-            for (int j = 0; j < 4; ++j) if (kt * 16 + 4 * g + j <= tq) { lo = fminf(lo, sc[j]); hi = fmaxf(hi, sc[j]); }
-        }
+        SEL_PASS({
+            _Pragma("unroll") for (int j = 0; j < 4; ++j) if (ktc * 16 + 4 * g + j <= tq) { lo = fminf(lo, sc[j]); hi = fmaxf(hi, sc[j]); }
+        });
         lo = fminf(lo, shx(lo, 16)); lo = fminf(lo, shx(lo, 32));
         hi = fmaxf(hi, shx(hi, 16)); hi = fmaxf(hi, shx(hi, 32));
         if (g == 0) { atomicMin(&mn[q], f2sort(lo)); atomicMax(&mx[q], f2sort(hi)); }
@@ -467,14 +471,12 @@
     __syncthreads();
     const float rlo = sort2f(mn[q]), rhi = sort2f(mx[q]);
     const float rscale = rhi > rlo ? 256.0f / (rhi - rlo) : 0.f;
-    for (int kt = w; kt <= c; kt += 8) {
-        const f32x4 sc = score(kt);
-#pragma unroll
-        for (int j = 0; j < 4; ++j) if (kt * 16 + 4 * g + j <= tq) {
+    SEL_PASS({
+        _Pragma("unroll") for (int j = 0; j < 4; ++j) if (ktc * 16 + 4 * g + j <= tq) {
             int b = (int)((sc[j] - rlo) * rscale); b = b > 255 ? 255 : (b < 0 ? 0 : b);
             atomicAdd(&hist[q * 256 + b], 1u);
         }
-    }
+    });
     __syncthreads();
     {
         const int row = tid >> 5, i = tid & 31;
@@ -497,17 +499,15 @@
     }
     __syncthreads();
     const int bstar = bsel[q];
-    for (int kt = w; kt <= c; kt += 8) {
-        const f32x4 sc = score(kt);
+    SEL_PASS({
         unsigned nib = 0;
-#pragma unroll
-        for (int j = 0; j < 4; ++j) if (kt * 16 + 4 * g + j <= tq) {
+        _Pragma("unroll") for (int j = 0; j < 4; ++j) if (ktc * 16 + 4 * g + j <= tq) {
             int b = (int)((sc[j] - rlo) * rscale); b = b > 255 ? 255 : (b < 0 ? 0 : b);
             if (b > bstar) nib |= 1u << j;
-            else if (b == bstar) { int pos = atomicAdd(&cnt[q], 1); if (pos < SEL_CAP) { u32x2 e; e[0] = (unsigned)f2sort(sc[j]) ^ 0x80000000u; e[1] = kt * 16 + 4 * g + j; list[q * SEL_CAP + pos] = e; } }
-        }
-        if (nib) atomicOr(&bits[q * 128 + (kt >> 1)], nib << ((kt & 1) * 16 + 4 * g));
-    }
+            else if (b == bstar) { int pos = atomicAdd(&cnt[q], 1); if (pos < SEL_CAP) { u32x2 e; e[0] = (unsigned)f2sort(sc[j]) ^ 0x80000000u; e[1] = ktc * 16 + 4 * g + j; list[q * SEL_CAP + pos] = e; } }
+        }
+        if (nib) atomicOr(&bits[q * 128 + (ktc >> 1)], nib << ((ktc & 1) * 16 + 4 * g));
+    });
     __syncthreads();
     {
         const int row = tid >> 5, i = tid & 31;
@@ -545,11 +545,23 @@
     }
 }
 
-struct AttnAcc { f32x16 o0, o1; float m, l; };
-DI void attn_init(AttnAcc& a) {
-#pragma unroll
-    for (int i = 0; i < 16; ++i) { a.o0[i] = 0.f; a.o1[i] = 0.f; }
-    a.m = -1.0e30f; a.l = 0.f;
+struct AttnAcc { f32x16 o0, o1; float nb, l; };
+DI void attn_init(AttnAcc& a, float nb) {
+    float z = 0.f; asm volatile("" : "+v"(z));
+#pragma unroll
+    for (int i = 0; i < 16; ++i) { a.o0[i] = z; a.o1[i] = z; }
+    a.nb = nb + z; a.l = z;
+}
+DI float attn_bound(const bf16x8 (&qf)[4], const float* gk) {
+    float qs = 0.f;
+#pragma unroll
+    for (int kk = 0; kk < 4; ++kk)
+#pragma unroll
+        for (int e = 0; e < 8; ++e) { const float v = bf2f((bf16_t)qf[kk][e]); qs += v * v; }
+    qs += shx(qs, 32);
+    float gm = fabsf(gk[ltid() & 63]);
+    for (int o = 32; o > 0; o >>= 1) gm = fmaxf(gm, shx(gm, o));
+    return sqrtf(qs) * gm * 8.1f;
 }
 struct KVFrag { bf16x8 k[4]; bf16x8 v[2][2]; };
 DI void kv_load(KVFrag& f, const bf16_t* Kt, const bf16_t* Vt, int lane) {
@@ -563,22 +575,17 @@
 DI void attn_step(AttnAcc& a, const KVFrag& f, const bf16x8 (&qf)[4], unsigned vm) {
     f32x16 st;
 #pragma unroll
-    for (int i = 0; i < 16; ++i) st[i] = 0.f;
+    for (int i = 0; i < 16; ++i) st[i] = -a.nb;
 #pragma unroll
     for (int kk = 0; kk < 4; ++kk) st = MFMA32(f.k[kk], qf[kk], st);
-    float mx = st[0];
-#pragma unroll
-    for (int i = 1; i < 16; ++i) mx = fmaxf(mx, st[i]);
-    mx = fmaxf(mx, shx(mx, 32));
-    const float mn = fmaxf(a.m, mx);
-    const float alpha = fexp2(a.m - mn);
-    a.m = mn;
-    float pv[16]; float ps = 0.f;
-#pragma unroll
-    for (int i = 0; i < 16; ++i) { float e = fexp2(st[i] - mn); e = (vm >> i) & 1u ? e : 0.f; pv[i] = e; ps += e; }
-    a.l = a.l * alpha + ps;
-#pragma unroll
-    for (int i = 0; i < 16; ++i) { a.o0[i] *= alpha; a.o1[i] *= alpha; }
+    float pv[16];
+#pragma unroll
+    for (int i = 0; i < 16; ++i) pv[i] = fexp2(st[i]);
+    if (__ballot(vm != 0xffffu) != 0ull) {
+#pragma unroll
+        for (int i = 0; i < 16; ++i) pv[i] = __int_as_float(__float_as_int(pv[i]) & __builtin_amdgcn_sbfe((int)vm, i, 1));
+    }
+    a.l += ((pv[0] + pv[1]) + (pv[2] + pv[3])) + ((pv[4] + pv[5]) + (pv[6] + pv[7])) + (((pv[8] + pv[9]) + (pv[10] + pv[11])) + ((pv[12] + pv[13]) + (pv[14] + pv[15])));
     u32x4 p0, p1;
 #pragma unroll
     for (int i = 0; i < 4; ++i) { p0[i] = cvt_pk_bf16(pv[2 * i], pv[2 * i + 1]); p1[i] = cvt_pk_bf16(pv[8 + 2 * i], pv[8 + 2 * i + 1]); }
@@ -592,7 +599,7 @@
 }
 DI int koff(int i, int h) { return 8 * (i >> 2) + 4 * h + (i & 3); }
 
-DI void attn_a_item(const Params& p, int bl, int hh, int rb) {
+DI void attn_a_item(const Params& p, int layer, int bl, int hh, int rb) {
     char* ws = p.ws;
     const int lane = ltid() & 63, w = ltid() >> 6, r = lane & 31, h = lane >> 5;
     const int g = hh >> 3, sh = 2 * g, n = S >> sh;
@@ -602,7 +609,7 @@
     const bf16_t* K = (const bf16_t*)(ws + OFF_KA) + (size_t)(bl * 24 + hh) * S * 64;
     const bf16_t* Vt = (const bf16_t*)(ws + OFF_VA) + (size_t)(bl * 24 + hh) * 64 * S;
     bf16x8 qf[4]; load_q(qf, Q + (size_t)(row0 + r) * 64, h);
-    AttnAcc a; attn_init(a);
+    AttnAcc a; attn_init(a, attn_bound(qf, p.qk_g + ((size_t)(layer * 3 + 0) * 2 + 1) * 64));
     const int kfirst = m0 >= 128 ? 0 : (128 - m0) / 32;
     const int tile0 = (rr * n + m0 - 128) / 32 + 0;
     KVFrag f; kv_load(f, K + (size_t)(tile0 + kfirst) * 2048, Vt + (size_t)(tile0 + kfirst) * 2048, lane);
@@ -631,7 +638,7 @@
         w1[0] = cvt_pk_bf16(a.o1[q4 * 4] * inv, a.o1[q4 * 4 + 1] * inv); w1[1] = cvt_pk_bf16(a.o1[q4 * 4 + 2] * inv, a.o1[q4 * 4 + 3] * inv);
         *(u32x2*)(o + 8 * q4 + 4 * h) = w0; *(u32x2*)(o + 32 + 8 * q4 + 4 * h) = w1;
     }
-    if (h == 0) ((float*)(ws + OFF_LSE))[((size_t)g * TG + tl) * 8 + (hh & 7)] = (a.m + __log2f(l)) * LN2F;
+    if (h == 0) ((float*)(ws + OFF_LSE))[((size_t)g * TG + tl) * 8 + (hh & 7)] = (a.nb + __log2f(l)) * LN2F;
 }
 
 DI void attn_store_gated(const Params& p, const AttnAcc& a, size_t tl, int col0, int h, bool st) {
@@ -652,7 +659,7 @@
     }
 }
 
-DI void attn_b_item(const Params& p, int bl, int hd, int qb, bool st) {
+DI void attn_b_item(const Params& p, int layer, int bl, int hd, int qb, bool st) {
     char* ws = p.ws;
     const int lane = ltid() & 63, w = ltid() >> 6, r = lane & 31, h = lane >> 5;
     const int q0 = qb * 256 + w * 32;
@@ -661,7 +668,7 @@
     const bf16_t* Vt = (const bf16_t*)(ws + OFF_VB) + (size_t)(bl * 8 + hd) * 64 * S;
     const unsigned* mrow = (const unsigned*)(ws + OFF_MASK) + ((size_t)bl * S + q0 + r) * 128;
     bf16x8 qf[4]; load_q(qf, Q + (size_t)(q0 + r) * 64, h);
-    AttnAcc a; attn_init(a);
+    AttnAcc a; attn_init(a, attn_bound(qf, p.qk_g + ((size_t)(layer * 3 + 1) * 2 + 1) * 64));
     const int nkt = q0 / 32 + 1;
     KVFrag f; kv_load(f, K, Vt, lane);
     unsigned mw = mrow[0];
@@ -677,7 +684,7 @@
     attn_store_gated(p, a, (size_t)bl * S + q0 + r, 512 + hd * 64, h, st);
 }
 
-DI void attn_c_item(const Params& p, int bl, int hd, int qb, bool st) {
+DI void attn_c_item(const Params& p, int layer, int bl, int hd, int qb, bool st) {
     char* ws = p.ws;
     const int lane = ltid() & 63, w = ltid() >> 6, r = lane & 31, h = lane >> 5;
     const int q0 = qb * 256 + w * 32, own = qb;
@@ -714,7 +721,7 @@
             if (bi >= 0) sel |= 1u << bi;
         }
     }
-    AttnAcc a; attn_init(a);
+    AttnAcc a; attn_init(a, attn_bound(qf, p.qk_g + ((size_t)(layer * 3 + 2) * 2 + 1) * 64));
     unsigned vis = 0;
     for (int nb = 0; nb < own; ++nb) if (__ballot((sel >> nb) & 1u) != 0ull) vis |= 1u << nb;
     const int ndiag = q0 / 32;
@@ -738,6 +745,103 @@
         f = fn; cb = nb2; ct = nt2; rem = rem2;
     }
     attn_store_gated(p, a, (size_t)bl * S + q0 + r, 1024 + hd * 64, h, st);
+}
+
+DI void attn_bc_item(const Params& p, int layer, int typ, int bl, int hd, int qb, bool st, char* shm) {
+    char* ws = p.ws;
+    const int tid = ltid(), lane = tid & 63, w = tid >> 6, r = lane & 31, h = lane >> 5;
+    const int q0 = qb * 256 + w * 32, own = qb, ndiag = q0 / 32;
+    const bf16_t* Q = (const bf16_t*)(ws + (typ ? OFF_QC : OFF_QB)) + (size_t)(bl * 8 + hd) * S * 64;
+    const bf16_t* K = (const bf16_t*)(ws + (typ ? OFF_KC : OFF_KB)) + (size_t)(bl * 8 + hd) * S * 64;
+    const bf16_t* Vt = (const bf16_t*)(ws + (typ ? OFF_VC : OFF_VB)) + (size_t)(bl * 8 + hd) * 64 * S;
+    const unsigned* mrow = (const unsigned*)(ws + OFF_MASK) + ((size_t)bl * S + q0 + r) * 128;
+    unsigned short* seq = (unsigned short*)(shm + 16384);
+    unsigned* wvis = (unsigned*)(shm + 16896);
+    bf16x8 qf[4]; load_q(qf, Q + (size_t)(q0 + r) * 64, h);
+    unsigned sel = 0, vis = 0;
+    if (typ == 1 && own > 0) {
+        const bf16_t* km = (const bf16_t*)(ws + OFF_KM) + (((size_t)(bl * 8 + hd) * 16 + (r & 15)) * 2) * 64;
+        f32x16 gt;
+#pragma unroll
+        for (int i = 0; i < 16; ++i) gt[i] = 0.f;
+#pragma unroll
+        for (int kk = 0; kk < 4; ++kk) {
+            bf16x8 ahi = *(const bf16x8*)(km + kk * 16 + h * 8), alo = *(const bf16x8*)(km + 64 + kk * 16 + h * 8);
+            if (r >= 16) { ahi = (bf16x8){0, 0, 0, 0, 0, 0, 0, 0}; alo = ahi; }
+            gt = MFMA32(ahi, qf[kk], gt); gt = MFMA32(alo, qf[kk], gt);
+        }
+        float gl[16];
+#pragma unroll
+        for (int i = 0; i < 8; ++i) {
+            const float mine = gt[i], oth = shx(mine, 32);
+            gl[8 * (i >> 2) + (i & 3)] = h == 0 ? mine : oth;
+            gl[8 * (i >> 2) + 4 + (i & 3)] = h == 0 ? oth : mine;
+        }
+#pragma unroll
+        for (int pick = 0; pick < 3; ++pick) {
+            float best = -3.0e38f; int bi = -1;
+#pragma unroll
+            for (int nb = 0; nb < 16; ++nb) { const bool ok = nb < own && !((sel >> nb) & 1u); if (ok && gl[nb] > best) { best = gl[nb]; bi = nb; } }
+            if (bi >= 0) sel |= 1u << bi;
+        }
+        for (int nb = 0; nb < own; ++nb) if (__ballot((sel >> nb) & 1u) != 0ull) vis |= 1u << nb;
+    }
+    if (typ == 0) vis = (1u << own) - 1u;
+    __syncthreads();
+    if (lane == 0) wvis[w] = vis;
+    __syncthreads();
+    if (tid == 0) {
+        unsigned bv = 0;
+        for (int i = 0; i < 8; ++i) bv |= wvis[i];
+        int n = 0;
+        for (int nb = 0; nb < own; ++nb) if ((bv >> nb) & 1u) for (int k = 0; k < 8; ++k) seq[n++] = (unsigned short)(nb * 8 + k);
+        for (int k = 0; k < 8; ++k) seq[n++] = (unsigned short)(own * 8 + k);
+        seq[255] = (unsigned short)n;
+    }
+    __syncthreads();
+    const int ntl = seq[255];
+    const bf16_t* gsrc = (tid < 256 ? K : Vt) + (size_t)(tid & 255) * 8;
+    char* lds_dst = shm + tid * 16;
+    u32x4 R = *(const u32x4*)(gsrc + (size_t)seq[0] * 2048);
+    *(u32x4*)lds_dst = R;
+    if (ntl > 1) R = *(const u32x4*)(gsrc + (size_t)seq[1] * 2048);
+    AttnAcc a; attn_init(a, attn_bound(qf, p.qk_g + ((size_t)(layer * 3 + 1 + typ) * 2 + 1) * 64));
+    unsigned mw = typ == 0 ? mrow[seq[0]] : 0u;
+    __syncthreads();
+    for (int t = 0; t < ntl; ++t) {
+        const int ct = seq[t], cb = ct >> 3;
+        unsigned mwn = 0;
+        if (typ == 0 && t + 1 < ntl) mwn = mrow[seq[t + 1]];
+        const bool need = cb < own ? ((vis >> cb) & 1u) != 0u : ct <= ndiag;
+        if (need) {
+            const char* buf = shm + (t & 1) * 8192;
+            KVFrag f;
+#pragma unroll
+            for (int kk = 0; kk < 4; ++kk) f.k[kk] = *(const bf16x8*)(buf + (kk * 64 + lane) * 16);
+#pragma unroll
+            for (int db = 0; db < 2; ++db)
+#pragma unroll
+                for (int u = 0; u < 2; ++u) f.v[db][u] = *(const bf16x8*)(buf + 4096 + ((db * 2 + u) * 64 + lane) * 16);
+            unsigned vm;
+            if (typ == 0) {
+                const unsigned ws4 = mw >> (4 * h);
+                vm = (ws4 & 0xfu) | ((ws4 >> 4) & 0xf0u) | ((ws4 >> 8) & 0xf00u) | ((ws4 >> 12) & 0xf000u);
+            } else if (cb < own) vm = ((sel >> cb) & 1u) ? 0xffffu : 0u;
+            else if (ct == ndiag) {
+                vm = 0;
+#pragma unroll
+                for (int i = 0; i < 16; ++i) if (koff(i, h) <= r) vm |= 1u << i;
+            } else vm = 0xffffu;
+            attn_step(a, f, qf, vm);
+        }
+        if (t + 1 < ntl) {
+            *(u32x4*)(lds_dst + ((t + 1) & 1) * 8192) = R;
+            if (t + 2 < ntl) R = *(const u32x4*)(gsrc + (size_t)seq[t + 2] * 2048);
+        }
+        mw = mwn;
+        __syncthreads();
+    }
+    attn_store_gated(p, a, (size_t)bl * S + q0 + r, (typ ? 1024 : 512) + hd * 64, h, st);
 }
 
 DI void merge_a_item(const Params& p, int item, bool st) {
@@ -779,18 +883,20 @@
     unsigned bartarget = 0;
     if (bid == 0 && threadIdx.x == 0) __hip_atomic_store(barcnt, 0u, __ATOMIC_RELAXED, __HIP_MEMORY_SCOPE_AGENT);
     phase_prep(p, shm_raw);
+    if (p.dupmask & 64) { __syncthreads(); phase_prep(p, shm_raw); }
     grid.sync();
 
-#define LAUNDER() do { asm volatile("" : "+s"(p.ws)); asm volatile("" : "+s"(p.out)); asm volatile("" : "+s"(p.x)); ws = p.ws; } while (0)
-    for (int grp = 0; grp < NGRP; ++grp) {
-        const int gtok0 = grp * TG;
-        for (int layer = 0; layer < DEPTH; ++layer) {
+#define LAUNDER() do { } while (0)
+    for (int layer = 0; layer < DEPTH; ++layer) {
+        for (int grp = 0; grp < NGRP; ++grp) {
+            const int gtok0 = grp * TG;
             LAUNDER();
             for (int rep = 0; rep <= (p.dupmask & 1); ++rep) {
                 EpiIn epi{&p, layer, gtok0};
-                gemm_phase<true>((const bf16_t*)(ws + OFF_WTIN) + (size_t)layer * NPAD * DM, DM, 0, NPAD, (const bf16_t*)(ws + OFF_XB), DM, 0, TG, DM, 1, epi, shm_g);
+                gemm_phase<true>((const bf16_t*)(ws + OFF_WTIN), DM, 0, NPAD, (const bf16_t*)(ws + OFF_XB), DM, 0, TG, DM, 1, epi, shm_g);
             }
             grid_barrier(barcnt, bartarget, (unsigned)G);
+            if (p.dupmask & 32) grid_barrier(barcnt, bartarget, (unsigned)G);
             LAUNDER();
             for (int rep = 0; rep <= ((p.dupmask >> 1) & 1); ++rep) {
                 const int nsel = BG * 256;
@@ -799,10 +905,11 @@
                     if (rnd * G >= nsel) break;
                     if (it < nsel) select_chunk(p, it % BG, 255 - it / BG, shm_raw);
                 }
-                for (int it = bid; it < BG * 24 * 16; it += G) attn_a_item(p, it / (24 * 16), (it / 16) % 24, it % 16);
+                for (int it = bid; it < BG * 24 * 16; it += G) attn_a_item(p, layer, it / (24 * 16), (it / 16) % 24, it % 16);
                 for (int it = bid; it < BG * 8 * 16; it += G) kmean_item(p, it / 128, (it / 16) & 7, it & 15, shm_raw);
             }
             grid_barrier(barcnt, bartarget, (unsigned)G);
+            if (p.dupmask & 32) grid_barrier(barcnt, bartarget, (unsigned)G);
             LAUNDER();
             for (int rep = ((p.dupmask >> 2) & 1); rep >= 0; --rep) {
                 const bool st = rep == 0;
@@ -812,29 +919,43 @@
                     if (rnd * G >= nbc) break;
                     if (it < nbc) {
                         const int qb = 15 - it / (2 * BG * 8), sub = it % (2 * BG * 8), typ = sub / (BG * 8), bl = (sub / 8) % BG, hd = sub & 7;
-                        if (typ == 0) attn_b_item(p, bl, hd, qb, st); else attn_c_item(p, bl, hd, qb, st);
+                        {
+#if ATTN_LDS
+                            attn_bc_item(p, layer, typ, bl, hd, qb, st, shm_raw);
+#else
+                            if (typ == 0) attn_b_item(p, layer, bl, hd, qb, st); else attn_c_item(p, layer, bl, hd, qb, st);
+#endif
+                        }
                     }
                 }
                 for (int it = bid; it < TG / 64; it += G) merge_a_item(p, it, st);
             }
             grid_barrier(barcnt, bartarget, (unsigned)G);
+            if (p.dupmask & 32) grid_barrier(barcnt, bartarget, (unsigned)G);
             LAUNDER();
             for (int rep = 0; rep <= ((p.dupmask >> 3) & 1); ++rep) {
                 EpiBr epi{&p};
                 gemm_phase<false>((const bf16_t*)(ws + OFF_WTBR) + (size_t)layer * 3 * DM * 512, 512, (size_t)DM * 512, DM, (const bf16_t*)(ws + OFF_SZ), 1536, 512, TG, 512, 3, epi, shm_g);
             }
             grid_barrier(barcnt, bartarget, (unsigned)G);
+            if (p.dupmask & 32) grid_barrier(barcnt, bartarget, (unsigned)G);
             LAUNDER();
             for (int rep = ((p.dupmask >> 4) & 1); rep >= 0; --rep) {
                 EpiOut epi{&p, layer, gtok0, rep == 0};
                 gemm_phase<false>((const bf16_t*)(ws + OFF_WTOUT) + (size_t)layer * DM * DM, DM, 0, DM, (const bf16_t*)(ws + OFF_MB), DM, 0, TG, DM, 1, epi, shm_g);
-                if (layer == DEPTH - 1 && grp + 1 < NGRP) {
-                    __syncthreads();
-                    int per = (TG + G - 1) / G; int tb = bid * per, te = tb + per < TG ? tb + per : TG;
-                    xprep_tokens(p.x + (size_t)(grp + 1) * TG * DM, (bf16_t*)(ws + OFF_XB), (float*)(ws + OFF_SS), tb, te);
+                if (rep == 0) {
+                    const int nl = grp + 1 < NGRP ? layer : layer + 1, ng = grp + 1 < NGRP ? grp + 1 : 0;
+                    if (nl < DEPTH) {
+                        __syncthreads();
+                        const float* xsrc = (nl == 0 ? p.x : (const float*)p.out) + (size_t)ng * TG * DM;
+                        int per = (TG + G - 1) / G; int tb = bid * per, te = tb + per < TG ? tb + per : TG;
+                        xprep_tokens(xsrc, (bf16_t*)(ws + OFF_XB), (float*)(ws + OFF_SS), tb, te);
+                        if (nl != layer) for (int it = bid; it < 16 * 204; it += G) convert_win_tile(p, nl, it, (float*)shm_raw);
+                    }
                 }
             }
             grid_barrier(barcnt, bartarget, (unsigned)G);
+            if (p.dupmask & 32) grid_barrier(barcnt, bartarget, (unsigned)G);
         }
     }
 }
```

Measured after the change: 5.959 ms. 14.2% less time.
